# Performance work log

Measured on AMD Instinct MI355X. Metric: run time of the kernel, lower is better.

Reference implementation:

```python
"""One inference step (DEPTH=2 layers) of a conditioned hybrid decoder trunk.

Each layer: adaLN-modulated RMSNorm -> one combined input projection whose columns
are split between two parallel head groups (HGRN2 gated linear recurrence with state
expansion, 8 heads x 128; multi-scale causal pooling mixer, 4 channel groups x 256)
-> concat -> one output projection -> gated residual; then adaLN-modulated RMSNorm ->
PEER product-key single-neuron expert retrieval -> gated residual. Final adaLN RMSNorm.

Inputs:
  x_prompt   (BATCH, SEQ, D_MODEL)          new sequences, positions 0..SEQ-1
  x_sample   (DEC_BATCH, DEC_SEQ, D_MODEL)  new tokens at positions PAST_LEN..PAST_LEN+DEC_SEQ-1
  c_prompt   (BATCH, D_MODEL), c_sample (DEC_BATCH, D_MODEL)  conditioning vectors
  state_hgrn (DEPTH, DEC_BATCH, HGRN_HEADS, HGRN_HEAD_DIM, HGRN_HEAD_DIM)  recurrent matrix state
  state_pool (DEPTH, DEC_BATCH, POOL_BUF, POOL_WIDTH)  last 15 pooling-input rows
  + weights (stacked over DEPTH where per-layer).
Output tuple:
  y_prompt          (BATCH, SEQ, D_MODEL)
  y_sample          (DEC_BATCH, DEC_SEQ, D_MODEL)
  new_hgrn_prompt   (DEPTH, BATCH, HGRN_HEADS, HGRN_HEAD_DIM, HGRN_HEAD_DIM)
  new_pool_prompt   (DEPTH, BATCH, POOL_BUF, POOL_WIDTH)
  new_hgrn_sample   (DEPTH, DEC_BATCH, HGRN_HEADS, HGRN_HEAD_DIM, HGRN_HEAD_DIM)
  new_pool_sample   (DEPTH, DEC_BATCH, POOL_BUF, POOL_WIDTH)
"""
import jax, jax.numpy as jnp
from jax import lax

D_MODEL = 2048
BATCH = 4
SEQ = 2048
DEPTH = 2
DEC_BATCH = 128
DEC_SEQ = 4
PAST_LEN = 16384

HGRN_WIDTH = D_MODEL // 2
HGRN_HEAD_DIM = 128
HGRN_HEADS = HGRN_WIDTH // HGRN_HEAD_DIM
HGRN_CHUNK = 64
POOL_WIDTH = D_MODEL - HGRN_WIDTH
POOL_WINDOWS = (2, 4, 8, 16)
POOL_GROUPS = len(POOL_WINDOWS)
POOL_GROUP_DIM = POOL_WIDTH // POOL_GROUPS
POOL_BUF = max(POOL_WINDOWS) - 1
IN_PROJ_WIDTH = 4 * HGRN_WIDTH + POOL_WIDTH
PEER_HEADS = 8
PEER_N_KEYS = 128
PEER_N_EXPERTS = PEER_N_KEYS ** 2
PEER_TOPK = 16
PEER_QUERY_DIM = 256
PEER_HALF = PEER_QUERY_DIM // 2
PEER_BLOCK = 128
N_MOD = 6
EPS = 1e-6


def rmsnorm(x, g):
    xf = x.astype(jnp.float32)
    y = xf * lax.rsqrt(jnp.mean(xf * xf, axis=-1, keepdims=True) + EPS)
    return (y * g.astype(jnp.float32)).astype(x.dtype)


def modulate(x, shift, scale):
    return x * (1 + scale[:, None]) + shift[:, None]


def hgrn2_chunked(q, k, v, log_f, s0, chunk):
    """Exact per-token recurrence S_t = diag(f_t) S_{t-1} + k_t v_t^T, o_t = S_t^T q_t,
    evaluated in chunks. q,k,log_f: (B,T,H,DK); v: (B,T,H,DV); s0: (B,H,DK,DV)."""
    dt = v.dtype
    B, T, H, DK = q.shape
    DV = v.shape[-1]
    n = -(-T // chunk)
    pad = n * chunk - T

    def prep(a):
        a = jnp.pad(a.astype(jnp.float32), ((0, 0), (0, pad), (0, 0), (0, 0)))
        return a.reshape(B, n, chunk, H, a.shape[-1]).swapaxes(0, 1)

    mask = jnp.tril(jnp.ones((chunk, chunk), dtype=bool))[None, :, :, None, None]

    def step(S, inp):
        qc, kc, vc, gc = inp
        G = jnp.cumsum(gc, axis=1)
        o_inter = jnp.einsum('bthk,bhkv->bthv', qc * jnp.exp(G), S)
        diff = G[:, :, None] - G[:, None, :]
        decay = jnp.exp(jnp.where(mask, diff, -jnp.inf))
        A = jnp.einsum('bthk,bshk,btshk->bths', qc, kc, decay)
        o_intra = jnp.einsum('bths,bshv->bthv', A, vc)
        g_end = G[:, -1]
        k_dec = kc * jnp.exp(g_end[:, None] - G)
        S_new = jnp.exp(g_end)[..., None] * S + jnp.einsum('bshk,bshv->bhkv', k_dec, vc)
        return S_new, o_inter + o_intra

    S_fin, o = lax.scan(step, s0.astype(jnp.float32), (prep(q), prep(k), prep(v), prep(log_f)))
    o = o.swapaxes(0, 1).reshape(B, n * chunk, H, DV)[:, :T]
    return o.astype(dt), S_fin.astype(s0.dtype)


def multiscale_pool(v, buf, start_pos):
    """Causal trailing-window means (windows 2/4/8/16 per channel group) minus the token,
    via cumulative sums over [buf ; v]. v: (B,T,POOL_WIDTH); buf: (B,POOL_BUF,POOL_WIDTH)
    holds the rows at positions start_pos-POOL_BUF..start_pos-1 (zeros if absent)."""
    B, T, W = v.shape
    full = jnp.concatenate([buf.astype(v.dtype), v], axis=1)
    cs = jnp.pad(jnp.cumsum(full.astype(jnp.float32), axis=1), ((0, 0), (1, 0), (0, 0)))
    pos = start_pos + jnp.arange(T, dtype=jnp.int32)
    vf = v.astype(jnp.float32)
    outs = []
    for gi, w in enumerate(POOL_WINDOWS):
        sl = slice(gi * POOL_GROUP_DIM, (gi + 1) * POOL_GROUP_DIM)
        hi = cs[:, POOL_BUF + 1:POOL_BUF + 1 + T, sl]
        lo = cs[:, POOL_BUF + 1 - w:POOL_BUF + 1 - w + T, sl]
        cnt = jnp.minimum(w, pos + 1).astype(jnp.float32)
        outs.append((hi - lo) / cnt[None, :, None] - vf[..., sl])
    pooled = jnp.stack(outs, axis=2)
    return pooled, full[:, -POOL_BUF:]


def peer_ffn(h, wq, keys, u_tab, v_tab):
    """PEER: 8 heads of product-key retrieval over N = n_keys^2 single-neuron experts."""
    B, T, D = h.shape
    N = B * T
    xt = h.reshape(N, D)
    qry = (xt @ wq).reshape(N, PEER_HEADS, 2, PEER_HALF).astype(jnp.float32)
    qry = qry * lax.rsqrt(jnp.mean(qry * qry, axis=-1, keepdims=True) + EPS)
    scores = jnp.einsum('nhpd,hpkd->nhpk', qry, keys.astype(jnp.float32))
    s1, i1 = lax.top_k(scores[:, :, 0], PEER_TOPK)
    s2, i2 = lax.top_k(scores[:, :, 1], PEER_TOPK)
    cand = (s1[..., :, None] + s2[..., None, :]).reshape(N, PEER_HEADS, PEER_TOPK * PEER_TOPK)
    cidx = (i1[..., :, None] * PEER_N_KEYS + i2[..., None, :]).reshape(N, PEER_HEADS, PEER_TOPK * PEER_TOPK)
    top_s, top_pos = lax.top_k(cand, PEER_TOPK)
    eidx = jnp.take_along_axis(cidx, top_pos, axis=-1)
    gate = jax.nn.softmax(top_s, axis=-1).astype(h.dtype)
    nb = -(-N // PEER_BLOCK)
    pad = nb * PEER_BLOCK - N
    xb = jnp.pad(xt, ((0, pad), (0, 0))).reshape(nb, PEER_BLOCK, D)
    eb = jnp.pad(eidx, ((0, pad), (0, 0), (0, 0))).reshape(nb, PEER_BLOCK, PEER_HEADS, PEER_TOPK)
    gb = jnp.pad(gate, ((0, pad), (0, 0), (0, 0))).reshape(nb, PEER_BLOCK, PEER_HEADS, PEER_TOPK)

    def block(args):
        xs, es, gs = args
        u = u_tab[es]
        a = jax.nn.gelu(jnp.einsum('bd,bhkd->bhk', xs, u), approximate=False) * gs
        return jnp.einsum('bhk,bhkd->bd', a, v_tab[es])

    out = lax.map(block, (xb, eb, gb)).reshape(nb * PEER_BLOCK, D)[:N]
    return out.reshape(B, T, D)


def hybrid_layer(x, c, hgrn_state, pool_buf, start_pos, lb, w_ada, b_ada, norm1_g, norm2_g,
                 w_in, w_out, hgrn_norm_g, pool_w, pool_b, pool_scale,
                 peer_wq, peer_keys, peer_u, peer_v):
    B, T, D = x.shape
    mod = jax.nn.silu(c) @ w_ada + b_ada
    sh1, sc1, g1, sh2, sc2, g2 = jnp.split(mod, N_MOD, axis=-1)
    h = modulate(rmsnorm(x, norm1_g), sh1, sc1)
    z = h @ w_in
    zq, zf, zi, zg, zp = jnp.split(
        z, [HGRN_WIDTH, 2 * HGRN_WIDTH, 3 * HGRN_WIDTH, 4 * HGRN_WIDTH], axis=-1)

    def heads(a):
        return a.reshape(B, T, HGRN_HEADS, HGRN_HEAD_DIM)

    q = jax.nn.silu(heads(zq))
    zf32 = heads(zf).astype(jnp.float32)
    lbh = lb.reshape(HGRN_HEADS, HGRN_HEAD_DIM).astype(jnp.float32)
    log_f = jnp.logaddexp(jnp.log(lbh), jnp.log1p(-lbh) + jax.nn.log_sigmoid(zf32))
    k = (1 - lbh) * jax.nn.sigmoid(-zf32)
    o, new_state = hgrn2_chunked(q, k, heads(zi), log_f, hgrn_state, min(HGRN_CHUNK, T))
    o_a = (rmsnorm(o, hgrn_norm_g) * jax.nn.silu(heads(zg))).reshape(B, T, HGRN_WIDTH)

    pooled, new_buf = multiscale_pool(zp, pool_buf, start_pos)
    pooled = pooled.astype(x.dtype)
    o_b = (jnp.einsum('btgi,gio->btgo', pooled, pool_w)
           + pool_b.reshape(POOL_GROUPS, POOL_GROUP_DIM)) * pool_scale.reshape(POOL_GROUPS, POOL_GROUP_DIM)
    o_b = o_b.reshape(B, T, POOL_WIDTH)

    mix = jnp.concatenate([o_a, o_b], axis=-1) @ w_out
    x = x + g1[:, None] * mix

    h2 = modulate(rmsnorm(x, norm2_g), sh2, sc2)
    x = x + g2[:, None] * peer_ffn(h2, peer_wq, peer_keys, peer_u, peer_v)
    return x, new_state, new_buf


def setup_inputs(seed: int = 0) -> dict:
    key = jax.random.key(seed)
    ks = jax.random.split(key, 24)

    def nrm(k, shape, scale):
        return jax.random.normal(k, shape, jnp.float32) * scale

    D = D_MODEL
    return {
        "x_prompt": nrm(ks[0], (BATCH, SEQ, D), 1.0),
        "x_sample": nrm(ks[1], (DEC_BATCH, DEC_SEQ, D), 1.0),
        "c_prompt": nrm(ks[2], (BATCH, D), 1.0),
        "c_sample": nrm(ks[3], (DEC_BATCH, D), 1.0),
        "state_hgrn": nrm(ks[4], (DEPTH, DEC_BATCH, HGRN_HEADS, HGRN_HEAD_DIM, HGRN_HEAD_DIM), 0.2),
        "state_pool": nrm(ks[5], (DEPTH, DEC_BATCH, POOL_BUF, POOL_WIDTH), 1.0),
        "w_ada": nrm(ks[6], (DEPTH, D, N_MOD * D), 0.5 * D ** -0.5),
        "b_ada": nrm(ks[7], (DEPTH, N_MOD * D), 0.01),
        "norm1_g": 1.0 + nrm(ks[8], (DEPTH, D), 0.02),
        "norm2_g": 1.0 + nrm(ks[9], (DEPTH, D), 0.02),
        "w_in": nrm(ks[10], (DEPTH, D, IN_PROJ_WIDTH), D ** -0.5),
        "w_out": nrm(ks[11], (DEPTH, D, D), D ** -0.5),
        "lb_logits": nrm(ks[12], (DEPTH, HGRN_WIDTH), 1.0),
        "hgrn_norm_g": 1.0 + nrm(ks[13], (DEPTH, HGRN_HEAD_DIM), 0.02),
        "pool_w": nrm(ks[14], (DEPTH, POOL_GROUPS, POOL_GROUP_DIM, POOL_GROUP_DIM), POOL_GROUP_DIM ** -0.5),
        "pool_b": nrm(ks[15], (DEPTH, POOL_WIDTH), 0.01),
        "pool_scale": 1.0 + nrm(ks[16], (DEPTH, POOL_WIDTH), 0.02),
        "peer_wq": nrm(ks[17], (DEPTH, D, PEER_HEADS * PEER_QUERY_DIM), D ** -0.5),
        "peer_keys": nrm(ks[18], (DEPTH, PEER_HEADS, 2, PEER_N_KEYS, PEER_HALF), PEER_HALF ** -0.5),
        "peer_u": nrm(ks[19], (DEPTH, PEER_N_EXPERTS, D), D ** -0.5),
        "peer_v": nrm(ks[20], (DEPTH, PEER_N_EXPERTS, D), PEER_HEADS ** -0.5),
        "final_g": 1.0 + nrm(ks[21], (D,), 0.02),
        "w_ada_final": nrm(ks[22], (D, 2 * D), 0.5 * D ** -0.5),
        "b_ada_final": nrm(ks[23], (2 * D,), 0.01),
    }


def reference(x_prompt, x_sample, c_prompt, c_sample, state_hgrn, state_pool,
              w_ada, b_ada, norm1_g, norm2_g, w_in, w_out, lb_logits, hgrn_norm_g,
              pool_w, pool_b, pool_scale, peer_wq, peer_keys, peer_u, peer_v,
              final_g, w_ada_final, b_ada_final):
    lb_all = jnp.cumsum(jax.nn.softmax(lb_logits.astype(jnp.float32), axis=0), axis=0)
    lb_all = lb_all - lb_all[0:1]

    zero_state = jnp.zeros((BATCH, HGRN_HEADS, HGRN_HEAD_DIM, HGRN_HEAD_DIM), x_prompt.dtype)
    zero_buf = jnp.zeros((BATCH, POOL_BUF, POOL_WIDTH), x_prompt.dtype)

    xp, xs = x_prompt, x_sample
    sp_list, bp_list, ss_list, bs_list = [], [], [], []
    for l in range(DEPTH):
        w = (lb_all[l], w_ada[l], b_ada[l], norm1_g[l], norm2_g[l], w_in[l], w_out[l],
             hgrn_norm_g[l], pool_w[l], pool_b[l], pool_scale[l],
             peer_wq[l], peer_keys[l], peer_u[l], peer_v[l])
        xp, sp, bp = hybrid_layer(xp, c_prompt, zero_state, zero_buf, 0, *w)
        xs, ss, bs = hybrid_layer(xs, c_sample, state_hgrn[l], state_pool[l], PAST_LEN, *w)
        sp_list.append(sp)
        bp_list.append(bp)
        ss_list.append(ss)
        bs_list.append(bs)

    def final_norm(x, c):
        mod = jax.nn.silu(c) @ w_ada_final + b_ada_final
        sh, sc = jnp.split(mod, 2, axis=-1)
        return modulate(rmsnorm(x, final_g), sh, sc)

    y_prompt = final_norm(xp, c_prompt)
    y_sample = final_norm(xs, c_sample)
    return (y_prompt, y_sample, jnp.stack(sp_list), jnp.stack(bp_list), jnp.stack(ss_list), jnp.stack(bs_list))
```

## Files before the change

kernel.hip:

```cpp
#ifndef HIPEMU
#include <hip/hip_runtime.h>
#include <cstdio>
#endif
#include <stdint.h>

#ifndef CFG_PB
#define CFG_PB 4
#define CFG_SEQ 2048
#define CFG_DB 128
#endif

#ifdef HIPEMU
#define DEV inline
#define LAS
#define READLANE_I(v, l) emu_readlane((v), (l))
#define READLANE_F(v, l) emu_readlane_f((v), (l))
#define MFMA_BF16(a, b, c) emu_mfma_bf16_16x16x32((a), (b), (c))
#define MFMA_F32(a, b, c) emu_mfma_f32_16x16x4((a), (b), (c))
#define __expf expf
#define __logf logf
#else
#define DEV __device__ __forceinline__
#define LAS __attribute__((address_space(3)))
#define READLANE_I(v, l) __builtin_amdgcn_readlane((v), (l))
#define READLANE_F(v, l) __uint_as_float((unsigned)__builtin_amdgcn_readlane((int)__float_as_uint(v), (l)))
#define MFMA_BF16(a, b, c) __builtin_amdgcn_mfma_f32_16x16x32_bf16((a), (b), (c), 0, 0, 0)
#define MFMA_F32(a, b, c) __builtin_amdgcn_mfma_f32_16x16x4f32((a), (b), (c), 0, 0, 0)
#endif

typedef unsigned short bf16_t;
typedef short bf16x8 __attribute__((ext_vector_type(8)));
typedef float f32x4 __attribute__((ext_vector_type(4)));
typedef unsigned u32x4 __attribute__((ext_vector_type(4)));
typedef unsigned u32x2 __attribute__((ext_vector_type(2)));

namespace cfg {
constexpr int D = 2048, PB = CFG_PB, SEQ = CFG_SEQ, DB = CFG_DB, DSEQ = 4;
constexpr int NP = PB * SEQ, NS = DB * DSEQ, NTOK = NP + NS, MPAD = (NTOK + 255) / 256 * 256;
constexpr int NC = PB + DB;
constexpr int HH = 8, HD = 128, PW = 1024, PBUF = 15, ZW = 5120;
constexpr int NE = 16384;
constexpr int NMOD = 6 * D;
constexpr int MODW = 2 * NMOD + 2 * D;
constexpr float EPS = 1e-6f;
constexpr int NCHAIN = PB * HH;
constexpr size_t OFF_Y = 0;
constexpr size_t OFF_HP = (size_t)NTOK * D;
constexpr size_t OFF_PP = OFF_HP + (size_t)2 * PB * HH * HD * HD;
constexpr size_t OFF_HS = OFF_PP + (size_t)2 * PB * PBUF * PW;
constexpr size_t OFF_PS = OFF_HS + (size_t)2 * DB * HH * HD * HD;
constexpr size_t OUT_TOTAL = OFF_PS + (size_t)2 * DB * PBUF * PW;
}
using namespace cfg;

struct Params {
    const float *x_prompt, *x_sample, *c_prompt, *c_sample, *state_hgrn, *state_pool, *w_ada, *b_ada, *norm1_g, *norm2_g, *w_in, *w_out,
        *lb_logits, *hgrn_norm_g, *pool_w, *pool_b, *pool_scale, *peer_wq, *peer_keys, *peer_u, *peer_v, *final_g, *w_ada_final, *b_ada_final;
    float* out;
    unsigned* bar; float* modbuf; bf16_t* csil; bf16_t* wt_ada; bf16_t* wt_in; bf16_t* wt_out; bf16_t* wt_q; bf16_t* wt_pool;
    unsigned char* u8; unsigned char* v8; float* su; float* sv; float* iscu; float* part; bf16_t* hg_oin; bf16_t* hg_ds; float* hg_gam; bf16_t* hg_qh; bf16_t* hg_sc; bf16_t* hA; bf16_t* hB; bf16_t* z; bf16_t* pooled; bf16_t* cat; float* xa; float* xb; float* qry; unsigned short* eidx; float* gate; bf16_t* ab16;
    int ph_lo, ph_hi;
};

DEV float bf2f(unsigned v) { return __uint_as_float(v << 16); }
#ifdef HIPEMU
DEV unsigned f2bf(float f) { unsigned u = __float_as_uint(f); u += 0x7fffu + ((u >> 16) & 1u); return u >> 16; }
DEV unsigned pack2(float lo, float hi) { return f2bf(lo) | (f2bf(hi) << 16); }
#else
typedef float f32x2_t __attribute__((ext_vector_type(2)));
typedef __bf16 bf16x2_t __attribute__((ext_vector_type(2)));
DEV unsigned pack2(float lo, float hi) { const f32x2_t v = {lo, hi}; return __builtin_bit_cast(unsigned, __builtin_convertvector(v, bf16x2_t)); }
DEV unsigned f2bf(float f) { return (unsigned)__builtin_bit_cast(unsigned short, (__bf16)f); }
#endif
DEV float lo16(unsigned w) { return __uint_as_float(w << 16); }
DEV float hi16(unsigned w) { return __uint_as_float(w & 0xffff0000u); }
DEV float wave_sum(float v) { v += __shfl_xor(v, 32); v += __shfl_xor(v, 16); v += __shfl_xor(v, 8); v += __shfl_xor(v, 4); v += __shfl_xor(v, 2); v += __shfl_xor(v, 1); return v; }
DEV float wave_max(float v) { v = fmaxf(v, __shfl_xor(v, 32)); v = fmaxf(v, __shfl_xor(v, 16)); v = fmaxf(v, __shfl_xor(v, 8)); v = fmaxf(v, __shfl_xor(v, 4)); v = fmaxf(v, __shfl_xor(v, 2)); v = fmaxf(v, __shfl_xor(v, 1)); return v; }
DEV float sigmoidf_(float x) { return 1.0f / (1.0f + __expf(-x)); }
DEV float siluf_(float x) { return x / (1.0f + __expf(-x)); }
DEV float gelu_erf(float x) { return 0.5f * x * (1.0f + erff(x * 0.70710678118f)); }
#ifdef HIPEMU
DEV int wave_id() { return (int)(threadIdx.x >> 6); }
#else
DEV int wave_id() { return __builtin_amdgcn_readfirstlane((int)(threadIdx.x >> 6)); }
#endif
DEV int tok_batch(int t) { return t < NP ? t / SEQ : PB + (t - NP) / DSEQ; }


#ifdef HIPEMU
static inline unsigned emu_fp8_enc1(float x) {
    const unsigned sgn = x < 0.f ? 0x80u : 0u; float a = fabsf(x);
    if (!(a == a)) return 0x7fu;
    if (a >= 448.f) return sgn | 0x7eu;
    if (a < 0.015625f) { const int q = (int)rintf(a * 512.f); return sgn | (unsigned)q; }
    int e = (int)floorf(log2f(a)); if (ldexpf(1.f, e) > a) --e; if (ldexpf(1.f, e + 1) <= a) ++e;
    int m = (int)rintf((a / ldexpf(1.f, e) - 1.f) * 8.f); if (m == 8) { m = 0; ++e; }
    if (e > 8) return sgn | 0x7eu;
    return sgn | (unsigned)((e + 7) << 3) | (unsigned)m;
}
static inline float emu_fp8_dec1(unsigned b) { const float sg = (b & 0x80u) ? -1.f : 1.f; const int e = (b >> 3) & 15, m = b & 7; return sg * (e == 0 ? m * 0.001953125f : (1.f + m * 0.125f) * ldexpf(1.f, e - 7)); }
DEV unsigned fp8x4_enc(float a, float b, float c, float d) { return emu_fp8_enc1(a) | (emu_fp8_enc1(b) << 8) | (emu_fp8_enc1(c) << 16) | (emu_fp8_enc1(d) << 24); }
DEV void fp8x4_dec(unsigned w, float* o) { o[0] = emu_fp8_dec1(w & 255u); o[1] = emu_fp8_dec1((w >> 8) & 255u); o[2] = emu_fp8_dec1((w >> 16) & 255u); o[3] = emu_fp8_dec1(w >> 24); }
#define DPP_XOR1(v) __shfl((v), emu_lane() ^ 1)
#define DPP_XOR2(v) __shfl((v), emu_lane() ^ 2)
#define DPP_HMIRROR(v) __shfl((v), (emu_lane() & ~7) | (7 - (emu_lane() & 7)))
#define DPP_XOR8(v) __shfl((v), emu_lane() ^ 8)
#define DPP_RMIRROR(v) __shfl((v), (emu_lane() & ~15) | (15 - (emu_lane() & 15)))
#define WAVE_LDS_SYNC() emu_wbar()
DEV float xsum16(float a, float b) { const bool hi = (emu_lane() & 16) != 0; return (hi ? b : a) + __shfl_xor(hi ? a : b, 16); }
DEV float xsum32(float a, float b) { const bool hi = (emu_lane() & 32) != 0; return (hi ? b : a) + __shfl_xor(hi ? a : b, 32); }
#else
typedef float f32x2v_t __attribute__((ext_vector_type(2)));
DEV unsigned fp8x4_enc(float a, float b, float c, float d) { int r = __builtin_amdgcn_cvt_pk_fp8_f32(a, b, 0, false); r = __builtin_amdgcn_cvt_pk_fp8_f32(c, d, r, true); return (unsigned)r; }
DEV void fp8x4_dec(unsigned w, float* o) { const f32x2v_t lo = __builtin_amdgcn_cvt_pk_f32_fp8((int)w, false), hi = __builtin_amdgcn_cvt_pk_f32_fp8((int)w, true); o[0] = lo[0]; o[1] = lo[1]; o[2] = hi[0]; o[3] = hi[1]; }
template <int CTRL> DEV float dpp_f(float v) { return __uint_as_float((unsigned)__builtin_amdgcn_update_dpp(0, (int)__float_as_uint(v), CTRL, 0xf, 0xf, true)); }
#define DPP_XOR1(v) dpp_f<0xB1>(v)
#define DPP_XOR2(v) dpp_f<0x4E>(v)
#define DPP_HMIRROR(v) dpp_f<0x141>(v)
#define DPP_XOR8(v) dpp_f<0x128>(v)
#define DPP_RMIRROR(v) dpp_f<0x140>(v)
#define WAVE_LDS_SYNC() asm volatile("s_waitcnt lgkmcnt(0)" ::: "memory")
DEV float xsum16(float a, float b) { const u32x2 r = __builtin_amdgcn_permlane16_swap(__float_as_uint(a), __float_as_uint(b), false, false); return __uint_as_float(r[0]) + __uint_as_float(r[1]); }
DEV float xsum32(float a, float b) { const u32x2 r = __builtin_amdgcn_permlane32_swap(__float_as_uint(a), __float_as_uint(b), false, false); return __uint_as_float(r[0]) + __uint_as_float(r[1]); }
#endif
typedef float f32x2 __attribute__((ext_vector_type(2)));
#ifdef HIPEMU
DEV void fp8x4_dec2(unsigned w, f32x2& lo, f32x2& hi) { float o[4]; fp8x4_dec(w, o); lo = (f32x2){o[0], o[1]}; hi = (f32x2){o[2], o[3]}; }
#else
DEV void fp8x4_dec2(unsigned w, f32x2& lo, f32x2& hi) { lo = __builtin_amdgcn_cvt_pk_f32_fp8((int)w, false); hi = __builtin_amdgcn_cvt_pk_f32_fp8((int)w, true); }
#endif
DEV void fp8x16_dec2(u32x4 q, f32x2* o) { fp8x4_dec2(q.x, o[0], o[1]); fp8x4_dec2(q.y, o[2], o[3]); fp8x4_dec2(q.z, o[4], o[5]); fp8x4_dec2(q.w, o[6], o[7]); }
#ifdef HIPEMU
static inline unsigned emu_fp4_enc1(float x) {
    const unsigned sgn = x < 0.f ? 8u : 0u; const float a = fabsf(x);
    const unsigned c = a < 0.25f ? 0u : (a < 0.75f ? 1u : (a < 1.25f ? 2u : (a < 1.75f ? 3u : (a < 2.5f ? 4u : (a < 3.5f ? 5u : (a < 5.0f ? 6u : 7u))))));
    return sgn | c;
}
static inline float emu_fp4_dec1(unsigned n) { const float t[8] = {0.f, 0.5f, 1.f, 1.5f, 2.f, 3.f, 4.f, 6.f}; return ((n & 8u) ? -1.f : 1.f) * t[n & 7u]; }
DEV unsigned fp4x4_enc(float a, float b, float c, float d) { return emu_fp4_enc1(a) | (emu_fp4_enc1(b) << 4) | (emu_fp4_enc1(c) << 8) | (emu_fp4_enc1(d) << 12); }
DEV void fp4x8_dec2(unsigned w, f32x2* o) {
    for (int k = 0; k < 4; ++k) o[k] = (f32x2){emu_fp4_dec1((w >> (8 * k)) & 15u), emu_fp4_dec1((w >> (8 * k + 4)) & 15u)};
}
#else
DEV unsigned fp4x4_enc(float a, float b, float c, float d) { unsigned r = 0u; r = __builtin_amdgcn_cvt_scalef32_pk_fp4_f32(r, a, b, 1.0f, 0); r = __builtin_amdgcn_cvt_scalef32_pk_fp4_f32(r, c, d, 1.0f, 1); return r & 0xffffu; }
DEV void fp4x8_dec2(unsigned w, f32x2* o) {
    o[0] = __builtin_amdgcn_cvt_scalef32_pk_f32_fp4(w, 1.0f, 0); o[1] = __builtin_amdgcn_cvt_scalef32_pk_f32_fp4(w, 1.0f, 1);
    o[2] = __builtin_amdgcn_cvt_scalef32_pk_f32_fp4(w, 1.0f, 2); o[3] = __builtin_amdgcn_cvt_scalef32_pk_f32_fp4(w, 1.0f, 3);
}
#endif
DEV void fp4x32_dec2(u32x4 q, f32x2* o) { fp4x8_dec2(q.x, o); fp4x8_dec2(q.y, o + 4); fp4x8_dec2(q.z, o + 8); fp4x8_dec2(q.w, o + 12); }

namespace pg8 {
constexpr int BM = 256, BK = 64, HALF = 128, HTB = HALF * BK * 2, STAGE_BYTES = 8 * HTB, NXCD = 8, WGM = 8;
DEV int lds_byte(int r, int c) { const int st = (r >> 4) * 2 + (c >> 5), rr = r & 15, cc = c & 31, ob = rr * 64 + cc * 2; return st * 1024 + (ob ^ (((ob >> 9) & 1) << 5)); }
DEV void stage_rc(int b, int& R, int& C) { const int st = b / 1024, sb = b % 1024, swz = sb ^ (((sb >> 9) & 1) << 5); R = (st >> 1) * 16 + swz / 64; C = (st & 1) * 32 + (swz % 64) / 2; }
DEV int perm32(int rho) { const int n = rho >> 4, i = rho & 15; return 8 * (i >> 2) + 4 * n + (i & 3); }
struct Unit { int pm, pn; };
struct Gemm { const bf16_t* A; const bf16_t* Bt; int M, N, K; };
struct StaticOrder {
    int nM, nN, nwg, G, c;
    DEV void init(int M, int N, int G_, int c_) { nM = M / BM; nN = N / BM; nwg = nM * nN; G = G_; c = c_; }
    DEV bool next(int i, Unit& u) const {
        const long L = (long)i * G + c; if (L >= nwg) return false;
        int wgid = (int)L; { const int q = nwg / NXCD, r = nwg % NXCD, xcd = wgid % NXCD, off = wgid / NXCD; wgid = (xcd < r ? xcd * (q + 1) : r * (q + 1) + (xcd - r) * q) + off; }
        const int nig = WGM * nN, gid = wgid / nig, fm = gid * WGM, gsz = (nM - fm) < WGM ? (nM - fm) : WGM;
        u.pm = fm + ((wgid % nig) % gsz); u.pn = (wgid % nig) / gsz; return true;
    }
    DEV void a_ready(const Unit&) const {}
    DEV void done(const Unit&) const {}
};
struct PoolOrder {
    int G, c;
    DEV bool next(int i, Unit& u) const { const int L = i * G + c; if (L >= 4 * (MPAD / 256)) return false; u.pm = L; u.pn = L / (MPAD / 256); return true; }
    DEV void a_ready(const Unit&) const {}
    DEV void done(const Unit&) const {}
};

struct EpiF32 {
    static constexpr bool PERM = false;
    float* C; int ldc;
    DEV void operator()(const f32x4 (&acc)[2][2][4][2], const Unit& u, int wr, int wc, int fr, int fq) const {
        const int row0 = u.pm * BM + wr * 64 + fr, col0 = u.pn * BM + wc * 32 + 4 * fq;
#pragma unroll
        for (int ai = 0; ai < 2; ++ai)
#pragma unroll
            for (int m = 0; m < 4; ++m) { float* rowp = C + (size_t)(row0 + ai * HALF + m * 16) * ldc + col0;
#pragma unroll
                for (int bj = 0; bj < 2; ++bj)
#pragma unroll
                    for (int n = 0; n < 2; ++n) *(f32x4*)(rowp + bj * HALF + n * 16) = acc[ai][bj][m][n]; }
    }
};
struct EpiAda {
    static constexpr bool PERM = false;
    float* C; const float* b_ada; const float* b_fin;
    DEV void operator()(const f32x4 (&acc)[2][2][4][2], const Unit& u, int wr, int wc, int fr, int fq) const {
        const int row0 = u.pm * BM + wr * 64 + fr, col0 = u.pn * BM + wc * 32 + 4 * fq;
        const float* bias = (u.pn * BM < 2 * NMOD) ? b_ada + col0 : b_fin + (col0 - 2 * NMOD);
        f32x4 bv[2][2];
#pragma unroll
        for (int bj = 0; bj < 2; ++bj)
#pragma unroll
            for (int n = 0; n < 2; ++n) bv[bj][n] = *(const f32x4*)(bias + bj * HALF + n * 16);
#pragma unroll
        for (int ai = 0; ai < 2; ++ai)
#pragma unroll
            for (int m = 0; m < 4; ++m) { float* rowp = C + (size_t)(row0 + ai * HALF + m * 16) * MODW + col0;
#pragma unroll
                for (int bj = 0; bj < 2; ++bj)
#pragma unroll
                    for (int n = 0; n < 2; ++n) *(f32x4*)(rowp + bj * HALF + n * 16) = acc[ai][bj][m][n] + bv[bj][n]; }
    }
};
struct EpiResid {
    static constexpr bool PERM = false;
    const float* xlo; const float* xhi; const float* gmod  ; float* out;
    DEV void operator()(const f32x4 (&acc)[2][2][4][2], const Unit& u, int wr, int wc, int fr, int fq) const {
        const int row0 = u.pm * BM + wr * 64 + fr, col0 = u.pn * BM + wc * 32 + 4 * fq;
#pragma unroll
        for (int ai = 0; ai < 2; ++ai)
#pragma unroll
            for (int m = 0; m < 4; ++m) {
                const int row = row0 + ai * HALF + m * 16;
                if (row < NTOK) {
                    const float* xr = (row < NP ? xlo + (size_t)row * D : xhi + (size_t)(row - NP) * D) + col0;
                    const float* gr = gmod + (size_t)tok_batch(row) * MODW + col0;
                    float* rowp = out + (size_t)row * D + col0;
#pragma unroll
                    for (int bj = 0; bj < 2; ++bj)
#pragma unroll
                        for (int n = 0; n < 2; ++n) { const f32x4 xv = *(const f32x4*)(xr + bj * HALF + n * 16), gv = *(const f32x4*)(gr + bj * HALF + n * 16);
                            *(f32x4*)(rowp + bj * HALF + n * 16) = xv + gv * acc[ai][bj][m][n]; }
                }
            }
    }
};
struct EpiBf16 {
    static constexpr bool PERM = true;
    bf16_t* O; int ldc;
    DEV void operator()(const f32x4 (&acc)[2][2][4][2], const Unit& u, int wr, int wc, int fr, int fq) const {
        const int row0 = u.pm * BM + wr * 64 + fr, col0 = u.pn * BM + wc * 32 + 8 * fq;
#pragma unroll
        for (int ai = 0; ai < 2; ++ai)
#pragma unroll
            for (int m = 0; m < 4; ++m) { bf16_t* rowp = O + (size_t)(row0 + ai * HALF + m * 16) * ldc + col0;
#pragma unroll
                for (int bj = 0; bj < 2; ++bj) { const f32x4 v0 = acc[ai][bj][m][0], v1 = acc[ai][bj][m][1];
                    u32x4 w; w.x = pack2(v0[0], v0[1]); w.y = pack2(v0[2], v0[3]); w.z = pack2(v1[0], v1[1]); w.w = pack2(v1[2], v1[3]);
                    *(u32x4*)(rowp + bj * HALF) = w; } }
    }
};
struct EpiPool {
    static constexpr bool PERM = true;
    bf16_t* cat; const float* pb; const float* ps;
    DEV void operator()(const f32x4 (&acc)[2][2][4][2], const Unit& u, int wr, int wc, int fr, int fq) const {
        const int g = u.pn, tok0 = u.pm * BM - g * MPAD + wr * 64 + fr, col0 = g * 256 + wc * 32 + 8 * fq;
#pragma unroll
        for (int bj = 0; bj < 2; ++bj) {
            const f32x4 b0 = *(const f32x4*)(pb + col0 + bj * HALF), b1 = *(const f32x4*)(pb + col0 + bj * HALF + 4);
            const f32x4 s0 = *(const f32x4*)(ps + col0 + bj * HALF), s1 = *(const f32x4*)(ps + col0 + bj * HALF + 4);
#pragma unroll
            for (int ai = 0; ai < 2; ++ai)
#pragma unroll
                for (int m = 0; m < 4; ++m) { const int tok = tok0 + ai * HALF + m * 16;
                    if (tok < NTOK) { const f32x4 v0 = (acc[ai][bj][m][0] + b0) * s0, v1 = (acc[ai][bj][m][1] + b1) * s1;
                        u32x4 w; w.x = pack2(v0[0], v0[1]); w.y = pack2(v0[2], v0[3]); w.z = pack2(v1[0], v1[1]); w.w = pack2(v1[2], v1[3]);
                        *(u32x4*)(cat + (size_t)tok * D + 1024 + col0 + bj * HALF) = w; } }
        }
    }
};

#ifdef HIPEMU
template <class Epi, class Sched>
static void gemm_phase(unsigned char*, const Gemm g, const Sched& S, const Epi& E) {
    const int tid = threadIdx.x, wid = tid >> 6, lane = tid & 63, wr = wid >> 2, wc = wid & 3, fr = lane & 15, fq = lane >> 4;
    Unit cur;
    for (int ui = 0; S.next(ui, cur); ++ui) {
        f32x4 acc[2][2][4][2];
        for (int ai = 0; ai < 2; ++ai) for (int bj = 0; bj < 2; ++bj) for (int m = 0; m < 4; ++m) for (int n = 0; n < 2; ++n) for (int j = 0; j < 4; ++j) {
            const int row = 256 * cur.pm + 128 * ai + 64 * wr + 16 * m + fr;
            const int col = Epi::PERM ? 256 * cur.pn + 128 * bj + 32 * wc + 8 * fq + 4 * n + j : 256 * cur.pn + 128 * bj + 32 * wc + 16 * n + 4 * fq + j;
            float s = 0.f;
            if ((row % emu_row_mod) < emu_row_limit) { const float* a = emu_f32_copy(g.A, (size_t)g.M * g.K) + (size_t)row * g.K; const float* b = emu_f32_copy(g.Bt, (size_t)g.N * g.K) + (size_t)col * g.K;
                for (int k = 0; k < g.K; ++k) s += a[k] * b[k]; }
            acc[ai][bj][m][n][j] = s; }
        E(acc, cur, wr, wc, fr, fq);
    }
    __syncthreads();
}
#else
template <class Epi, class Sched>
__device__ __forceinline__ void gemm_phase(LAS unsigned char* lds, const Gemm g, const Sched& S, const Epi& E) {
    const int tid = threadIdx.x, wid = __builtin_amdgcn_readfirstlane(tid >> 6), lane = tid & 63, wr = wid >> 2, wc = wid & 3, fr = lane & 15, fq = lane >> 4;
    int K = g.K; asm volatile("" : "+s"(K));
    const int nt = K / BK;
    unsigned voffA[2], voffB[2];
#pragma unroll
    for (int i = 0; i < 2; ++i) { int R, C; stage_rc(tid * 16 + i * 8192, R, C); const int Rb = Epi::PERM ? ((R & ~31) + perm32(R & 31)) : R;
        voffA[i] = (unsigned)(R * K + C) * 2u; voffB[i] = (unsigned)(Rb * K + C) * 2u; }
    const size_t kstep = (size_t)(BK * 2);
    const size_t hstep = (size_t)HALF * K * 2;
    const size_t tstep = 2 * hstep;
    const unsigned ldsw = (unsigned)wid * 1024u;
    const int aoff = lds_byte(wr * 64 + fr, fq * 8), boff = lds_byte(wc * 32 + fr, fq * 8);
#define PG8_SA(b, h) (((b) * 2 + (h)) * HTB)
#define PG8_SB(b, h) ((4 + (b) * 2 + (h)) * HTB)
#define PG8_STAGE(bufoff, gbase, voff) do { _Pragma("unroll") for (int _i = 0; _i < 2; ++_i) \
        __builtin_amdgcn_global_load_lds((const unsigned*)((const char*)(gbase) + (voff)[_i]), (LAS unsigned*)(lds + (bufoff) + ldsw + _i * 8192), 16, 0, 0); } while (0)
#define PG8_LDA(dst, b, h) do { _Pragma("unroll") for (int m = 0; m < 4; ++m) _Pragma("unroll") for (int k = 0; k < 2; ++k) dst[m][k] = *(const LAS bf16x8*)(lds + PG8_SA(b, h) + aoff + m * 2048 + k * 1024); } while (0)
#define PG8_LDB(dst, b, h) do { _Pragma("unroll") for (int n = 0; n < 2; ++n) _Pragma("unroll") for (int k = 0; k < 2; ++k) dst[n][k] = *(const LAS bf16x8*)(lds + PG8_SB(b, h) + boff + n * 2048 + k * 1024); } while (0)
#define PG8_MMA(ai, bj, At, Bt) do { __builtin_amdgcn_s_setprio(1); _Pragma("unroll") for (int m = 0; m < 4; ++m) _Pragma("unroll") for (int n = 0; n < 2; ++n) _Pragma("unroll") for (int k = 0; k < 2; ++k) \
        acc[ai][bj][m][n] = __builtin_amdgcn_mfma_f32_16x16x32_bf16(Bt[n][k], At[m][k], acc[ai][bj][m][n], 0, 0, 0); __builtin_amdgcn_s_setprio(0); } while (0)
#define PG8_WAIT_V(n) asm volatile("s_waitcnt vmcnt(" #n ")" ::: "memory")
#define PG8_WAIT_L(n) asm volatile("s_waitcnt lgkmcnt(" #n ")" ::: "memory")
#define PG8_BAR __builtin_amdgcn_s_barrier()
#define PG8_SCHED __builtin_amdgcn_sched_barrier(0)
    Unit cur, nxt; int ui = 0;
    if (!S.next(0, cur)) return;
    f32x4 acc[2][2][4][2];
#pragma unroll
    for (int a = 0; a < 2; ++a)
#pragma unroll
        for (int b = 0; b < 2; ++b)
#pragma unroll
            for (int m = 0; m < 4; ++m)
#pragma unroll
                for (int n = 0; n < 2; ++n) acc[a][b][m][n] = (f32x4){0.f, 0.f, 0.f, 0.f};
    bf16x8 At[4][2], B0[2][2], B1[2][2];
    const char* cA = (const char*)g.A + (size_t)cur.pm * tstep; const char* cB = (const char*)g.Bt + (size_t)cur.pn * tstep;
    S.a_ready(cur);
    PG8_STAGE(PG8_SB(0, 0), cB, voffB); PG8_STAGE(PG8_SA(0, 0), cA, voffA); PG8_STAGE(PG8_SB(0, 1), cB + hstep, voffB); PG8_STAGE(PG8_SA(0, 1), cA + hstep, voffA);
    if (wr == 1) PG8_BAR;
    PG8_WAIT_V(4); PG8_BAR;
    PG8_STAGE(PG8_SB(1, 0), cB + kstep, voffB); PG8_STAGE(PG8_SA(1, 0), cA + kstep, voffA); PG8_STAGE(PG8_SB(1, 1), cB + hstep + kstep, voffB);
    PG8_WAIT_V(6); PG8_BAR;
    for (;;) {
        const bool has_next = S.next(ui + 1, nxt);
        const char* nA = has_next ? (const char*)g.A + (size_t)nxt.pm * tstep : cA; const char* nB = has_next ? (const char*)g.Bt + (size_t)nxt.pn * tstep : cB;
        for (int t = 0; t < nt; t += 2) {
            const bool last = (t == nt - 2);
            const char* a1 = cA + (size_t)(t + 1) * kstep;
            const char* a2 = last ? nA : cA + (size_t)(t + 2) * kstep; const char* b2 = last ? nB : cB + (size_t)(t + 2) * kstep;
            const char* a3 = a2 + kstep; const char* b3 = b2 + kstep;
            if (last && has_next) S.a_ready(nxt);
            PG8_LDB(B0, 0, 0); PG8_SCHED; PG8_LDA(At, 0, 0); PG8_STAGE(PG8_SA(1, 1), a1 + hstep, voffA);
            PG8_WAIT_L(8); PG8_BAR; PG8_WAIT_L(0); PG8_MMA(0, 0, At, B0); PG8_BAR; PG8_SCHED;
            PG8_LDB(B1, 0, 1); PG8_STAGE(PG8_SB(0, 0), b2, voffB);
            PG8_BAR; PG8_WAIT_L(0); PG8_MMA(0, 1, At, B1); PG8_BAR;
            PG8_LDA(At, 0, 1); PG8_STAGE(PG8_SA(0, 0), a2, voffA);
            PG8_BAR; PG8_WAIT_L(0); PG8_MMA(1, 0, At, B0); PG8_BAR; PG8_SCHED;
            PG8_STAGE(PG8_SB(0, 1), b2 + hstep, voffB);
            PG8_WAIT_V(6); PG8_BAR; PG8_MMA(1, 1, At, B1); PG8_BAR;
            PG8_LDB(B0, 1, 0); PG8_SCHED; PG8_LDA(At, 1, 0); PG8_STAGE(PG8_SA(0, 1), a2 + hstep, voffA);
            PG8_WAIT_L(8); PG8_BAR; PG8_WAIT_L(0); PG8_MMA(0, 0, At, B0); PG8_BAR; PG8_SCHED;
            PG8_LDB(B1, 1, 1); PG8_STAGE(PG8_SB(1, 0), b3, voffB);
            PG8_BAR; PG8_WAIT_L(0); PG8_MMA(0, 1, At, B1); PG8_BAR;
            PG8_LDA(At, 1, 1); PG8_STAGE(PG8_SA(1, 0), a3, voffA);
            PG8_BAR; PG8_WAIT_L(0); PG8_MMA(1, 0, At, B0); PG8_BAR; PG8_SCHED;
            PG8_STAGE(PG8_SB(1, 1), b3 + hstep, voffB);
            PG8_WAIT_V(6); PG8_BAR; PG8_MMA(1, 1, At, B1); PG8_BAR;
        }
        { int tz = threadIdx.x; asm volatile("" : "+v"(tz)); const int wz = tz >> 6, lz = tz & 63;
          E(acc, cur, wz >> 2, wz & 3, lz & 15, lz >> 4); } S.done(cur);
        if (!has_next) break;
#pragma unroll
        for (int a = 0; a < 2; ++a)
#pragma unroll
            for (int b = 0; b < 2; ++b)
#pragma unroll
                for (int m = 0; m < 4; ++m)
#pragma unroll
                    for (int n = 0; n < 2; ++n) acc[a][b][m][n] = (f32x4){0.f, 0.f, 0.f, 0.f};
        cur = nxt; cA = nA; cB = nB; ++ui;
    }
    PG8_WAIT_V(0);
    if (wr == 0) PG8_BAR;
    PG8_BAR;
#undef PG8_SA
#undef PG8_SB
#undef PG8_STAGE
#undef PG8_LDA
#undef PG8_LDB
#undef PG8_MMA
#undef PG8_WAIT_V
#undef PG8_WAIT_L
#undef PG8_BAR
#undef PG8_SCHED
}
#endif
}

constexpr int MBIG = (NP / 256) * 256;
template <class F> DEV void small_gemm(const bf16_t* A, const bf16_t* Bt, int K, unsigned char* lds, const F& f) {
    const int tid = threadIdx.x, lane = tid & 63, w = tid >> 6, g = lane >> 4, c16 = lane & 15;
    const int tiles_m = (NTOK - MBIG + 63) / 64, ntiles = tiles_m * 32, kw = K / 8;
    float* part = (float*)lds;
    for (int tl = blockIdx.x; tl < ntiles; tl += gridDim.x) {
        const int r0 = MBIG + (tl / 32) * 64, n0 = (tl % 32) * 64;
        f32x4 acc[4][4];
#pragma unroll
        for (int i = 0; i < 4; ++i)
#pragma unroll
            for (int j = 0; j < 4; ++j) acc[i][j] = (f32x4){0.f, 0.f, 0.f, 0.f};
        for (int k0 = w * kw; k0 < (w + 1) * kw; k0 += 128) {
            bf16x8 af[4][4], bfr[4][4];
#pragma unroll
            for (int u = 0; u < 4; ++u)
#pragma unroll
                for (int i = 0; i < 4; ++i) { int arow = r0 + 16 * i + c16; if (arow >= MPAD) arow = MPAD - 1;
                    af[u][i] = *(const bf16x8*)(A + (size_t)arow * K + k0 + 32 * u + 8 * g); bfr[u][i] = *(const bf16x8*)(Bt + (size_t)(n0 + 16 * i + c16) * K + k0 + 32 * u + 8 * g); }
#pragma unroll
            for (int u = 0; u < 4; ++u)
#pragma unroll
                for (int i = 0; i < 4; ++i)
#pragma unroll
                    for (int j = 0; j < 4; ++j) acc[i][j] = MFMA_BF16(af[u][i], bfr[u][j], acc[i][j]);
        }
#pragma unroll
        for (int i = 0; i < 4; ++i)
#pragma unroll
            for (int j = 0; j < 4; ++j)
#pragma unroll
                for (int r = 0; r < 4; ++r) part[(w * 64 + 16 * i + 4 * g + r) * 68 + 16 * j + c16] = acc[i][j][r];
        __syncthreads();
        {
            const int row = tid >> 3, c8 = (tid & 7) * 8; f32x4 s0 = (f32x4){0.f, 0.f, 0.f, 0.f}, s1 = s0;
#pragma unroll
            for (int ww = 0; ww < 8; ++ww) { s0 += *(const f32x4*)(part + (ww * 64 + row) * 68 + c8); s1 += *(const f32x4*)(part + (ww * 64 + row) * 68 + c8 + 4); }
            if (r0 + row < NTOK) f(r0 + row, n0 + c8, s0, s1);
        }
        __syncthreads();
    }
}
struct SmallResid { const float* xlo; const float* xhi; const float* gmod; float* out;
    DEV void operator()(int row, int col, f32x4 v0, f32x4 v1) const { const float* xr = (row < NP ? xlo + (size_t)row * D : xhi + (size_t)(row - NP) * D) + col; const float* gr = gmod + (size_t)tok_batch(row) * MODW + col;
        float* o = out + (size_t)row * D + col; *(f32x4*)o = *(const f32x4*)xr + *(const f32x4*)gr * v0; *(f32x4*)(o + 4) = *(const f32x4*)(xr + 4) + *(const f32x4*)(gr + 4) * v1; } };
struct SmallF32 { float* out; DEV void operator()(int row, int col, f32x4 v0, f32x4 v1) const { float* o = out + (size_t)row * D + col; *(f32x4*)o = v0; *(f32x4*)(o + 4) = v1; } };

DEV void transpose_tile(const float* src, int ld_src, bf16_t* dst, int ld_dst, float* tile) {
    const int tid = threadIdx.x;
#pragma unroll
    for (int i = 0; i < 2; ++i) { const int idx = tid + i * 512, r = idx >> 4, c4 = idx & 15; const f32x4 v = *(const f32x4*)(src + (size_t)r * ld_src + c4 * 4);
        float* t = tile + r * 65 + c4 * 4; t[0] = v[0]; t[1] = v[1]; t[2] = v[2]; t[3] = v[3]; }
    __syncthreads();
    const int n = tid >> 3, kg = tid & 7; const float* t = tile + (kg * 8) * 65 + n;
    u32x4 w; w.x = pack2(t[0], t[65]); w.y = pack2(t[2 * 65], t[3 * 65]); w.z = pack2(t[4 * 65], t[5 * 65]); w.w = pack2(t[6 * 65], t[7 * 65]);
    *(u32x4*)(dst + (size_t)n * ld_dst + kg * 8) = w;
    __syncthreads();
}
DEV int cvt_job_tiles(int j) { const int K = j < 9 ? 2048 : 256; const int N = j < 2 ? NMOD : (j == 2 ? 2 * D : (j < 5 ? ZW : (j < 9 ? D : 256))); return (K / 64) * (N / 64); }
constexpr int TBL_SLOT = 10240, TBL_VP1 = 4 * NE - 2 * TBL_SLOT;
DEV int gemm_in_idle_blocks() { const int nwg = (MPAD / 256) * (ZW / 256), G = (int)gridDim.x, rounds = (nwg + G - 1) / G, full = nwg - (rounds - 1) * G; return G - full; }
DEV bool tbl_deferred() { return gemm_in_idle_blocks() >= 32; }
DEV void table_row_to_fp8(const Params& p, int vr, int lane) {
    const int l = vr / (2 * NE), which = (vr % (2 * NE)) / NE, e = vr % NE, rr = l * NE + e;
    const float* src = (which ? p.peer_v : p.peer_u) + (size_t)rr * D;
    f32x4 v[8]; float am = 0.f;
#pragma unroll
    for (int k = 0; k < 8; ++k) { v[k] = *(const f32x4*)(src + 4 * lane + 256 * k); am = fmaxf(am, fmaxf(fmaxf(fabsf(v[k][0]), fabsf(v[k][1])), fmaxf(fabsf(v[k][2]), fabsf(v[k][3])))); }
    am = wave_max(am);
    if (which == 0) {
        unsigned char* tab = p.u8 + (size_t)l * NE * D;
        const float sc = am > 0.f ? 224.0f / am : 1.0f;
#pragma unroll
        for (int k = 0; k < 8; ++k) *(unsigned*)(tab + ((size_t)(2 * k + (lane >> 5)) * NE + e) * 128 + 4 * (lane & 31)) = fp8x4_enc(v[k][0] * sc, v[k][1] * sc, v[k][2] * sc, v[k][3] * sc);
        if (lane == 0) p.su[rr] = am > 0.f ? am * (1.0f / 224.0f) : 1.0f;
    } else {
        unsigned char* tab = p.v8 + (size_t)l * NE * (D / 2);
        const float sc = am > 0.f ? 6.0f / am : 1.0f;
#pragma unroll
        for (int k = 0; k < 8; ++k) *(unsigned short*)(tab + ((size_t)k * NE + e) * 128 + 2 * lane) = (unsigned short)fp4x4_enc(v[k][0] * sc, v[k][1] * sc, v[k][2] * sc, v[k][3] * sc);
        if (lane == 0) p.sv[rr] = am > 0.f ? am * (1.0f / 6.0f) : 1.0f;
    }
}
DEV void phase_tbl_slot(const Params& p, int l) {
    const int idle = gemm_in_idle_blocks(), first = (int)gridDim.x - idle;
    if (idle < 32 || (int)blockIdx.x < first) return;
    const int gw = ((int)blockIdx.x - first) * 8 + wave_id(), nw = idle * 8, lo = TBL_VP1 + l * TBL_SLOT;
    for (int vr = lo + gw; vr < lo + TBL_SLOT; vr += nw) table_row_to_fp8(p, vr, threadIdx.x & 63);
}
DEV void phase_convert(const Params& p, unsigned char* lds, int part) {
    float* tile = (float*)lds;
    const int tid = threadIdx.x;
    const int q_lo = part == 0 ? 0 : 3, q_hi = part == 0 ? 3 : 17;
    int total = 0;
#pragma unroll
    for (int q = 0; q < 17; ++q) if (q >= q_lo && q < q_hi) total += cvt_job_tiles(q);
    for (int tl = blockIdx.x; tl < total; tl += gridDim.x) {
        int j = 0, loc = 0, base = 0;
#pragma unroll
        for (int q = 0; q < 17; ++q) if (q >= q_lo && q < q_hi) { const int cnt = cvt_job_tiles(q); if (tl >= base && tl < base + cnt) { j = q; loc = tl - base; } base += cnt; }
        const float* src; bf16_t* dst; int K = 2048, N;
        if (j < 2) { N = NMOD; src = p.w_ada + (size_t)j * 2048 * NMOD; dst = p.wt_ada + (size_t)j * NMOD * 2048; }
        else if (j == 2) { N = 2 * D; src = p.w_ada_final; dst = p.wt_ada + (size_t)2 * NMOD * 2048; }
        else if (j < 5) { N = ZW; src = p.w_in + (size_t)(j - 3) * 2048 * ZW; dst = p.wt_in + (size_t)(j - 3) * ZW * 2048; }
        else if (j < 7) { N = D; src = p.w_out + (size_t)(j - 5) * D * D; dst = p.wt_out + (size_t)(j - 5) * D * D; }
        else if (j < 9) { N = D; src = p.peer_wq + (size_t)(j - 7) * D * D; dst = p.wt_q + (size_t)(j - 7) * D * D; }
        else { K = 256; N = 256; src = p.pool_w + (size_t)(j - 9) * 65536; dst = p.wt_pool + (size_t)(j - 9) * 65536; }
        const int ntn = N / 64, kt = loc / ntn, nt = loc % ntn;
        transpose_tile(src + (size_t)kt * 64 * N + nt * 64, N, dst + (size_t)nt * 64 * K + kt * 64, K, tile);
    }
    const size_t gt = (size_t)blockIdx.x * 512 + tid, gs = (size_t)gridDim.x * 512;
    if (part == 1) {
        constexpr int NADA = MODW / 256;
        const int vend = tbl_deferred() ? TBL_VP1 : 4 * NE, R1 = (vend / 8) * 7;
        const bool uneven = (int)gridDim.x > NADA + 16;
        for (int seg = 0; seg < 2; ++seg) {
            int gw, nw, r_lo, r_hi;
            if (!uneven) { if (seg) break; gw = blockIdx.x * 8 + wave_id(); nw = gridDim.x * 8; r_lo = 0; r_hi = vend; }
            else if (seg == 0) { gw = blockIdx.x * 8 + wave_id(); nw = gridDim.x * 8; r_lo = 0; r_hi = R1; }
            else { if ((int)blockIdx.x < NADA) break; gw = ((int)blockIdx.x - NADA) * 8 + wave_id(); nw = ((int)gridDim.x - NADA) * 8; r_lo = R1; r_hi = vend; }
            for (int vr = r_lo + gw; vr < r_hi; vr += nw) table_row_to_fp8(p, vr, tid & 63);
        }
    }
    if (part == 0) for (size_t i = gt; i < (size_t)256 * D / 8; i += gs) {
        const int row = (int)(i / (D / 8)), c8 = (int)(i % (D / 8)) * 8; u32x4 w = (u32x4){0u, 0u, 0u, 0u};
        if (row < NC) { const float* s = (row < PB ? p.c_prompt + (size_t)row * D : p.c_sample + (size_t)(row - PB) * D) + c8;
            const f32x4 a = *(const f32x4*)s, b = *(const f32x4*)(s + 4);
            w.x = pack2(siluf_(a[0]), siluf_(a[1])); w.y = pack2(siluf_(a[2]), siluf_(a[3])); w.z = pack2(siluf_(b[0]), siluf_(b[1])); w.w = pack2(siluf_(b[2]), siluf_(b[3])); }
        *(u32x4*)(p.csil + i * 8) = w;
    }
}

DEV void phase_norm(const Params& p, const float* xlo, const float* xhi, const float* gn, int sh_off, int sc_off, bf16_t* obf, float* of32) {
    const int lane = threadIdx.x & 63, gw = blockIdx.x * 8 + wave_id(), nw = gridDim.x * 8;
    for (int t = gw; t < NTOK; t += nw) {
        const float* xr = t < NP ? xlo + (size_t)t * D : xhi + (size_t)(t - NP) * D;
        const float* mrow = p.modbuf + (size_t)tok_batch(t) * MODW;
        f32x4 v[8]; float ss = 0.f;
#pragma unroll
        for (int c = 0; c < 4; ++c) { const int col = c * 512 + lane * 8; v[2 * c] = *(const f32x4*)(xr + col); v[2 * c + 1] = *(const f32x4*)(xr + col + 4);
#pragma unroll
            for (int j = 0; j < 4; ++j) ss += v[2 * c][j] * v[2 * c][j] + v[2 * c + 1][j] * v[2 * c + 1][j]; }
        ss = wave_sum(ss);
        const float rstd = rsqrtf(ss * (1.0f / D) + EPS);
#pragma unroll
        for (int c = 0; c < 4; ++c) { const int col = c * 512 + lane * 8; f32x4 y[2];
#pragma unroll
            for (int q = 0; q < 2; ++q) { const f32x4 g4 = *(const f32x4*)(gn + col + 4 * q), sc = *(const f32x4*)(mrow + sc_off + col + 4 * q), sh = *(const f32x4*)(mrow + sh_off + col + 4 * q);
                y[q] = (v[2 * c + q] * rstd) * g4 * (sc + 1.0f) + sh; }
            if (obf) { u32x4 w; w.x = pack2(y[0][0], y[0][1]); w.y = pack2(y[0][2], y[0][3]); w.z = pack2(y[1][0], y[1][1]); w.w = pack2(y[1][2], y[1][3]); *(u32x4*)(obf + (size_t)t * D + col) = w; }
            else { *(f32x4*)(of32 + (size_t)t * D + col) = y[0]; *(f32x4*)(of32 + (size_t)t * D + col + 4) = y[1]; }
        }
    }
}

namespace hg {
constexpr int QS = 136, VS = 72;
constexpr int O_QT = 0, O_QH = O_QT + 64 * QS * 2, O_KT = O_QH + 64 * QS * 2, O_KDT = O_KT + 160 * QS * 2, O_VT = O_KDT + 128 * VS * 2,
              O_AB = O_VT + 128 * VS * 2, O_GS = O_AB + 64 * VS * 2, O_END = O_GS + 4 * 128 * 4;
constexpr int OS = 132;
static_assert(O_END <= 163840 - 64, "HGRN LDS layout too large");
constexpr int NCHUNK = SEQ / 64, NUNIT = PB * HH * NCHUNK;
}
DEV int kt_rowbase(int i) { return i == 0 ? 0 : (i == 1 ? 16 : (i == 2 ? 48 : 96)); }

DEV void hgrn_pre_unit(const Params& p, int l, int unit, unsigned char* lds) {
    using namespace hg;
    const int tid = threadIdx.x, lane = tid & 63, w = tid >> 6, g = lane >> 4, c16 = lane & 15;
    const int c = unit % NCHUNK, bh = unit / NCHUNK, b = bh / HH, h = bh % HH;
    bf16_t* Qt = (bf16_t*)(lds + O_QT); bf16_t* Qh = (bf16_t*)(lds + O_QH); bf16_t* Kt = (bf16_t*)(lds + O_KT);
    bf16_t* Kdt = (bf16_t*)(lds + O_KDT); bf16_t* Vt = (bf16_t*)(lds + O_VT); bf16_t* Ab = (bf16_t*)(lds + O_AB); float* Gs = (float*)(lds + O_GS);
    const int kk = tid & 127, sj = tid >> 7;
    float lbv = 0.f;
    if (l > 0) lbv = sigmoidf_(p.lb_logits[HH * HD + h * HD + kk] - p.lb_logits[h * HD + kk]);
    const float oml = 1.0f - lbv;
    for (int i = tid; i < 64 * VS / 2; i += 512) ((unsigned*)Ab)[i] = 0u;
    const size_t row0 = (size_t)b * SEQ + c * 64;
    float Gl[16], qv[16], kv[16];
    {
        const bf16_t* zr = p.z + (row0 + sj * 16) * ZW + h * HD + kk;
        unsigned short zq16[16], zf16[16], zi16[16];
#pragma unroll
        for (int s = 0; s < 16; ++s) { zq16[s] = zr[(size_t)s * ZW]; zf16[s] = zr[(size_t)s * ZW + 1024]; zi16[s] = zr[(size_t)s * ZW + 2048]; }
        float run = 0.f; unsigned vpk[8];
#pragma unroll
        for (int s = 0; s < 16; ++s) {
            const float zq = bf2f(zq16[s]), zf = fminf(fmaxf(bf2f(zf16[s]), -80.f), 80.f);
            const float e = __expf(-zf), sg = 1.0f / (1.0f + e);
            const float f = lbv + oml * sg;
            run += __logf(f); Gl[s] = run;
            kv[s] = oml * (e * sg);
            qv[s] = siluf_(zq);
            if (s & 1) vpk[s >> 1] |= (unsigned)zi16[s] << 16; else vpk[s >> 1] = zi16[s];
        }
        Gs[sj * 128 + kk] = run;
        *(u32x4*)(Vt + kk * VS + sj * 16) = (u32x4){vpk[0], vpk[1], vpk[2], vpk[3]}; *(u32x4*)(Vt + kk * VS + sj * 16 + 8) = (u32x4){vpk[4], vpk[5], vpk[6], vpk[7]};
    }
    __syncthreads();
    float Gend;
    {
        const float g0 = Gs[kk], g1 = Gs[128 + kk], g2 = Gs[256 + kk], g3 = Gs[384 + kk];
        float Gb[4]; Gb[0] = 0.f; Gb[1] = g0; Gb[2] = g0 + g1; Gb[3] = g0 + g1 + g2; Gend = Gb[3] + g3;
        const float Gbj = sj == 0 ? Gb[0] : (sj == 1 ? Gb[1] : (sj == 2 ? Gb[2] : Gb[3]));
        const float eGb = __expf(Gbj);
        unsigned kd[8]; unsigned qh[8];
#pragma unroll
        for (int s = 0; s < 16; ++s) {
            const int t = sj * 16 + s;
            const float q1 = qv[s] * __expf(Gl[s]);
            Qt[t * QS + kk] = (bf16_t)f2bf(q1);
            const unsigned qhv = f2bf(q1 * eGb);
            Qh[t * QS + kk] = (bf16_t)qhv;
#pragma unroll
            for (int i = 0; i < 4; ++i) if (i >= sj) Kt[(kt_rowbase(i) + t) * QS + kk] = (bf16_t)f2bf(kv[s] * __expf(fminf(Gb[i] - Gbj - Gl[s], 60.f)));
            const unsigned kdv = f2bf(kv[s] * __expf(Gend - Gbj - Gl[s]));
            if (s & 1) kd[s >> 1] |= kdv << 16; else kd[s >> 1] = kdv;
        }
        *(u32x4*)(Kdt + kk * VS + sj * 16) = (u32x4){kd[0], kd[1], kd[2], kd[3]}; *(u32x4*)(Kdt + kk * VS + sj * 16 + 8) = (u32x4){kd[4], kd[5], kd[6], kd[7]};
        if (sj == 0) p.hg_gam[(size_t)unit * HD + kk] = __expf(Gend);
    }
    __syncthreads();
    {
        const int t = tid >> 3, part = tid & 7;
        const u32x4 a = *(const u32x4*)(Qh + t * QS + 16 * part), b2 = *(const u32x4*)(Qh + t * QS + 16 * part + 8);
        bf16_t* dst = p.hg_qh + (row0 + t) * 1024 + h * HD + 16 * part; *(u32x4*)dst = a; *(u32x4*)(dst + 8) = b2;
    }
    for (int blk = w; blk < 10; blk += 8) {
        int bi, bjj;
        if (blk == 0) { bi = 0; bjj = 0; } else if (blk < 3) { bi = 1; bjj = blk - 1; } else if (blk < 6) { bi = 2; bjj = blk - 3; } else { bi = 3; bjj = blk - 6; }
        f32x4 acc = (f32x4){0.f, 0.f, 0.f, 0.f};
#pragma unroll
        for (int ks = 0; ks < 4; ++ks) {
            const bf16x8 a = *(const bf16x8*)(Qt + (16 * bi + c16) * QS + 32 * ks + 8 * g);
            const bf16x8 bb = *(const bf16x8*)(Kt + (kt_rowbase(bi) + 16 * bjj + c16) * QS + 32 * ks + 8 * g);
            acc = MFMA_BF16(a, bb, acc);
        }
#pragma unroll
        for (int r = 0; r < 4; ++r) { const int tl = 4 * g + r; float v = acc[r]; if (bi == bjj && c16 > tl) v = 0.f; Ab[(16 * bi + tl) * VS + 16 * bjj + c16] = (bf16_t)f2bf(v); }
    }
    __syncthreads();
    {
        u32x2* oin = (u32x2*)(p.hg_oin + (size_t)unit * 64 * 128);
#pragma unroll
        for (int tt = 0; tt < 4; ++tt) {
            f32x4 acc = (f32x4){0.f, 0.f, 0.f, 0.f};
#pragma unroll
            for (int ks = 0; ks < 2; ++ks) {
                const bf16x8 a = *(const bf16x8*)(Ab + (16 * tt + c16) * VS + 32 * ks + 8 * g);
                const bf16x8 bb = *(const bf16x8*)(Vt + (16 * w + c16) * VS + 32 * ks + 8 * g);
                acc = MFMA_BF16(a, bb, acc);
            }
            oin[(tt * 8 + w) * 64 + lane] = (u32x2){pack2(acc[0], acc[1]), pack2(acc[2], acc[3])};
        }
        u32x2* ds = (u32x2*)(p.hg_ds + (size_t)unit * 128 * 128);
#pragma unroll
        for (int vt = 0; vt < 8; ++vt) {
            f32x4 acc = (f32x4){0.f, 0.f, 0.f, 0.f};
#pragma unroll
            for (int ks = 0; ks < 2; ++ks) {
                const bf16x8 a = *(const bf16x8*)(Kdt + (16 * w + c16) * VS + 32 * ks + 8 * g);
                const bf16x8 bb = *(const bf16x8*)(Vt + (16 * vt + c16) * VS + 32 * ks + 8 * g);
                acc = MFMA_BF16(a, bb, acc);
            }
            ds[(w * 8 + vt) * 64 + lane] = (u32x2){pack2(acc[0], acc[1]), pack2(acc[2], acc[3])};
        }
    }
    __syncthreads();
}

DEV void hgrn_scan_unit(const Params& p, int l, int su) {
    using namespace hg;
    const int tid = threadIdx.x, lane = tid & 63, w = tid >> 6, g = lane >> 4, c16 = lane & 15;
    const int vt = su % 8, bh = su / 8, b = bh / HH, h = bh % HH;
    f32x4 S = (f32x4){0.f, 0.f, 0.f, 0.f};
    constexpr int CB = NCHUNK < 16 ? NCHUNK : 16;
    static_assert(NCHUNK % CB == 0, "chunk batch");
    for (int c0 = 0; c0 < NCHUNK; c0 += CB) {
        u32x2 dw[CB]; f32x4 gm[CB];
#pragma unroll
        for (int i = 0; i < CB; ++i) { const size_t unit = (size_t)bh * NCHUNK + c0 + i;
            dw[i] = ((const u32x2*)(p.hg_ds + unit * 128 * 128))[(w * 8 + vt) * 64 + lane]; gm[i] = *(const f32x4*)(p.hg_gam + unit * HD + 16 * w + 4 * g); }
#pragma unroll
        for (int i = 0; i < CB; ++i) { const size_t unit = (size_t)bh * NCHUNK + c0 + i;
            u32x2 sw; sw.x = pack2(S[0], S[1]); sw.y = pack2(S[2], S[3]);
            *(u32x2*)(p.hg_sc + (unit * 128 + 16 * vt + c16) * 128 + 16 * w + 4 * g) = sw;
            const f32x4 d = (f32x4){lo16(dw[i].x), hi16(dw[i].x), lo16(dw[i].y), hi16(dw[i].y)};
            S = S * gm[i] + d; }
    }
    float* so = p.out + OFF_HP + ((size_t)(l * PB + b) * HH + h) * HD * HD;
#pragma unroll
    for (int r = 0; r < 4; ++r) so[(size_t)(16 * w + 4 * g + r) * HD + 16 * vt + c16] = S[r];
}

DEV void hgrn_post_unit(const Params& p, int l, int unit, unsigned char* lds) {
    using namespace hg;
    const int tid = threadIdx.x, lane = tid & 63, w = tid >> 6, g = lane >> 4, c16 = lane & 15;
    const int c = unit % NCHUNK, bh = unit / NCHUNK, b = bh / HH, h = bh % HH;
    float* Ob = (float*)lds;
    const size_t row0 = (size_t)b * SEQ + c * 64;
    const u32x2* oin = (const u32x2*)(p.hg_oin + (size_t)unit * 64 * 128);
    u32x2 ow[4];
#pragma unroll
    for (int tt = 0; tt < 4; ++tt) ow[tt] = oin[(tt * 8 + w) * 64 + lane];
    bf16x8 bfr[4], af[4][4];
    if (c > 0) {
#pragma unroll
        for (int ks = 0; ks < 4; ++ks) bfr[ks] = *(const bf16x8*)(p.hg_sc + ((size_t)unit * 128 + 16 * w + c16) * 128 + 32 * ks + 8 * g);
#pragma unroll
        for (int tt = 0; tt < 4; ++tt)
#pragma unroll
            for (int ks = 0; ks < 4; ++ks) af[tt][ks] = *(const bf16x8*)(p.hg_qh + (row0 + 16 * tt + c16) * 1024 + h * HD + 32 * ks + 8 * g);
    }
    const bf16_t* zgp = p.z + (row0 + (tid >> 3)) * ZW + 3072 + h * HD + 16 * (tid & 7);
    const u32x4 za = *(const u32x4*)zgp, zc = *(const u32x4*)(zgp + 8);
    f32x4 acc[4];
#pragma unroll
    for (int tt = 0; tt < 4; ++tt) acc[tt] = (f32x4){lo16(ow[tt].x), hi16(ow[tt].x), lo16(ow[tt].y), hi16(ow[tt].y)};
    if (c > 0) {
#pragma unroll
        for (int tt = 0; tt < 4; ++tt)
#pragma unroll
            for (int ks = 0; ks < 4; ++ks) acc[tt] = MFMA_BF16(af[tt][ks], bfr[ks], acc[tt]);
    }
#pragma unroll
    for (int tt = 0; tt < 4; ++tt)
#pragma unroll
        for (int r = 0; r < 4; ++r) Ob[(16 * tt + 4 * g + r) * OS + 16 * w + c16] = acc[tt][r];
    __syncthreads();
    {
        const int t = tid >> 3, part = tid & 7; const size_t row = row0 + t;
        float ov[16]; float ss = 0.f;
#pragma unroll
        for (int q = 0; q < 4; ++q) { const f32x4 x = *(const f32x4*)(Ob + t * OS + 16 * part + 4 * q); ov[4 * q] = x[0]; ov[4 * q + 1] = x[1]; ov[4 * q + 2] = x[2]; ov[4 * q + 3] = x[3];
            ss += x[0] * x[0] + x[1] * x[1] + x[2] * x[2] + x[3] * x[3]; }
        ss += __shfl_xor(ss, 1); ss += __shfl_xor(ss, 2); ss += __shfl_xor(ss, 4);
        const float rstd = rsqrtf(ss * (1.0f / HD) + EPS);
        const unsigned zw[8] = {za.x, za.y, za.z, za.w, zc.x, zc.y, zc.z, zc.w};
        const float* gn = p.hgrn_norm_g + l * HD + 16 * part;
        unsigned ow[8];
#pragma unroll
        for (int q = 0; q < 8; ++q) { const float a0 = ov[2 * q] * rstd * gn[2 * q] * siluf_(lo16(zw[q])), a1 = ov[2 * q + 1] * rstd * gn[2 * q + 1] * siluf_(hi16(zw[q])); ow[q] = pack2(a0, a1); }
        bf16_t* dst = p.cat + row * D + h * HD + 16 * part;
        *(u32x4*)dst = (u32x4){ow[0], ow[1], ow[2], ow[3]}; *(u32x4*)(dst + 8) = (u32x4){ow[4], ow[5], ow[6], ow[7]};
    }
    __syncthreads();
}

DEV void hgrn_sample_unit(const Params& p, int l, int unit, unsigned char* lds) {
    const int tid = threadIdx.x, lane = tid & 63, w = tid >> 6;
    const int b = unit / HH, h = unit % HH;
    float* fS = (float*)lds; float* kS = fS + 512; float* qS = kS + 512; float* vS = qS + 512; float* red = vS + 512; float* part = red + 4 * 4 * 128;
    const int r0 = NP + b * DSEQ;
    {
        const int t = tid >> 7, kk = tid & 127; const bf16_t* zr = p.z + (size_t)(r0 + t) * ZW + h * HD + kk;
        float lbv = 0.f; if (l > 0) lbv = sigmoidf_(p.lb_logits[HH * HD + h * HD + kk] - p.lb_logits[h * HD + kk]);
        const float zq = bf2f(zr[0]), zf = fminf(fmaxf(bf2f(zr[1024]), -80.f), 80.f), zi = bf2f(zr[2048]);
        const float e = __expf(-zf), sg = 1.0f / (1.0f + e);
        fS[tid] = lbv + (1.0f - lbv) * sg; kS[tid] = (1.0f - lbv) * (e * sg); qS[tid] = siluf_(zq); vS[tid] = zi;
    }
    const int v = tid & 127, kq = tid >> 7;
    const float* s0 = p.state_hgrn + ((size_t)(l * DB + b) * HH + h) * HD * HD + (size_t)(32 * kq) * HD + v;
    float S[32];
#pragma unroll
    for (int i = 0; i < 32; ++i) S[i] = s0[(size_t)i * HD];
    __syncthreads();
#pragma unroll
    for (int t = 0; t < 4; ++t) {
        const float vv = vS[t * 128 + v]; float po = 0.f;
#pragma unroll
        for (int i = 0; i < 32; ++i) { const int kk = t * 128 + 32 * kq + i; S[i] = fS[kk] * S[i] + kS[kk] * vv; po += qS[kk] * S[i]; }
        red[(t * 4 + kq) * 128 + v] = po;
    }
    float* so = p.out + OFF_HS + ((size_t)(l * DB + b) * HH + h) * HD * HD + (size_t)(32 * kq) * HD + v;
#pragma unroll
    for (int i = 0; i < 32; ++i) so[(size_t)i * HD] = S[i];
    __syncthreads();
    {
        const int t = tid >> 7; const float o = red[(t * 4 + 0) * 128 + v] + red[(t * 4 + 1) * 128 + v] + red[(t * 4 + 2) * 128 + v] + red[(t * 4 + 3) * 128 + v];
        const float ss = wave_sum(o * o);
        if (lane == 0) part[w] = ss;
        __syncthreads();
        const float tot = part[2 * t] + part[2 * t + 1];
        const float rstd = rsqrtf(tot * (1.0f / HD) + EPS);
        const float zg = bf2f(p.z[(size_t)(r0 + t) * ZW + 3072 + h * HD + v]);
        p.cat[(size_t)(r0 + t) * D + h * HD + v] = (bf16_t)f2bf(o * rstd * p.hgrn_norm_g[l * HD + v] * siluf_(zg));
    }
    __syncthreads();
}

DEV void pool_pre_unit(const Params& p, int l, int unit) {
    const int tid = threadIdx.x, tk = tid >> 7, cg = tid & 127, c = cg * 8, gi = cg >> 5, wnd = 2 << gi;
    const int r = unit * 4 + tk;
    if (r >= NTOK) return;
    f32x2 sum[4] = {{0.f, 0.f}, {0.f, 0.f}, {0.f, 0.f}, {0.f, 0.f}}; float cur[8];
    float cnt;
    if (r < NP) {
        const int t = r % SEQ; const int n = (wnd < t + 1) ? wnd : (t + 1); cnt = (float)n;
        u32x4 q[16];
#pragma unroll
        for (int j = 0; j < 16; ++j) q[j] = (j < n) ? *(const u32x4*)(p.z + (size_t)(r - j) * ZW + 4096 + c) : (u32x4){0u, 0u, 0u, 0u};
#pragma unroll
        for (int j = 0; j < 16; ++j) { sum[0] += (f32x2){lo16(q[j].x), hi16(q[j].x)}; sum[1] += (f32x2){lo16(q[j].y), hi16(q[j].y)}; sum[2] += (f32x2){lo16(q[j].z), hi16(q[j].z)}; sum[3] += (f32x2){lo16(q[j].w), hi16(q[j].w)}; }
        cur[0] = lo16(q[0].x); cur[1] = hi16(q[0].x); cur[2] = lo16(q[0].y); cur[3] = hi16(q[0].y); cur[4] = lo16(q[0].z); cur[5] = hi16(q[0].z); cur[6] = lo16(q[0].w); cur[7] = hi16(q[0].w);
        if (t >= SEQ - PBUF) { float* o = p.out + OFF_PP + ((size_t)(l * PB + r / SEQ) * PBUF + (t - (SEQ - PBUF))) * PW + c;
            *(f32x4*)o = (f32x4){cur[0], cur[1], cur[2], cur[3]}; *(f32x4*)(o + 4) = (f32x4){cur[4], cur[5], cur[6], cur[7]}; }
    } else {
        const int bb = (r - NP) / DSEQ, t = (r - NP) % DSEQ; cnt = (float)wnd;
        const float* sp = p.state_pool + (size_t)(l * DB + bb) * PBUF * PW + c;
        u32x4 q[4]; f32x4 sa[15], sb[15];
#pragma unroll
        for (int j = 0; j < 4; ++j) q[j] = (j <= t && j < wnd) ? *(const u32x4*)(p.z + (size_t)(NP + bb * DSEQ + t - j) * ZW + 4096 + c) : (u32x4){0u, 0u, 0u, 0u};
#pragma unroll
        for (int j = 1; j < 16; ++j) {
            const int back = j - t;
            const bool use = (back >= 1) && (j < wnd);
            const float* srow = sp + (size_t)(PBUF - (use ? back : 1)) * PW;
            sa[j - 1] = use ? *(const f32x4*)srow : (f32x4){0.f, 0.f, 0.f, 0.f}; sb[j - 1] = use ? *(const f32x4*)(srow + 4) : (f32x4){0.f, 0.f, 0.f, 0.f};
        }
#pragma unroll
        for (int j = 0; j < 4; ++j) { sum[0] += (f32x2){lo16(q[j].x), hi16(q[j].x)}; sum[1] += (f32x2){lo16(q[j].y), hi16(q[j].y)}; sum[2] += (f32x2){lo16(q[j].z), hi16(q[j].z)}; sum[3] += (f32x2){lo16(q[j].w), hi16(q[j].w)}; }
#pragma unroll
        for (int j = 0; j < 15; ++j) { sum[0] += (f32x2){sa[j][0], sa[j][1]}; sum[1] += (f32x2){sa[j][2], sa[j][3]}; sum[2] += (f32x2){sb[j][0], sb[j][1]}; sum[3] += (f32x2){sb[j][2], sb[j][3]}; }
        cur[0] = lo16(q[0].x); cur[1] = hi16(q[0].x); cur[2] = lo16(q[0].y); cur[3] = hi16(q[0].y); cur[4] = lo16(q[0].z); cur[5] = hi16(q[0].z); cur[6] = lo16(q[0].w); cur[7] = hi16(q[0].w);
        float* ob = p.out + OFF_PS + (size_t)(l * DB + bb) * PBUF * PW + c;
        { float* o = ob + (size_t)(11 + t) * PW; *(f32x4*)o = (f32x4){cur[0], cur[1], cur[2], cur[3]}; *(f32x4*)(o + 4) = (f32x4){cur[4], cur[5], cur[6], cur[7]}; }
        for (int i = t; i < 11; i += 4) { const float* s2 = sp + (size_t)(4 + i) * PW; float* o = ob + (size_t)i * PW; *(f32x4*)o = *(const f32x4*)s2; *(f32x4*)(o + 4) = *(const f32x4*)(s2 + 4); }
    }
    const float inv = 1.0f / cnt;
    u32x4 w; w.x = pack2(sum[0][0] * inv - cur[0], sum[0][1] * inv - cur[1]); w.y = pack2(sum[1][0] * inv - cur[2], sum[1][1] * inv - cur[3]);
    w.z = pack2(sum[2][0] * inv - cur[4], sum[2][1] * inv - cur[5]); w.w = pack2(sum[3][0] * inv - cur[6], sum[3][1] * inv - cur[7]);
    *(u32x4*)(p.pooled + ((size_t)gi * MPAD + r) * 256 + (c & 255)) = w;
}

#ifndef PROBE_SUB
#define PROBE_SUB 0
#endif
DEV void phase_mix1(const Params& p, int l, unsigned char* lds) {
    for (int rep = 0; rep < (PROBE_SUB == 1 ? 2 : 1); ++rep) for (int u = blockIdx.x; u < hg::NUNIT; u += gridDim.x) hgrn_pre_unit(p, l, u, lds);
    for (int rep = 0; rep < (PROBE_SUB == 2 ? 2 : 1); ++rep) for (int u = blockIdx.x; u < DB * HH; u += gridDim.x) hgrn_sample_unit(p, l, u, lds);
    for (int rep = 0; rep < (PROBE_SUB == 3 ? 2 : 1); ++rep) for (int u = blockIdx.x; u < (NTOK + 3) / 4; u += gridDim.x) pool_pre_unit(p, l, u);
}
DEV void phase_mix2(const Params& p, int l) { for (int u = blockIdx.x; u < PB * HH * 8; u += gridDim.x) hgrn_scan_unit(p, l, u); }
DEV void phase_mix3(const Params& p, int l, unsigned char* lds) { for (int u = blockIdx.x; u < hg::NUNIT; u += gridDim.x) hgrn_post_unit(p, l, u, lds); }

#ifdef HIPEMU
#define MBCNT(mask) __builtin_popcountll((mask) & ((1ull << emu_lane()) - 1ull))
#define POPC64(m) __builtin_popcountll(m)
#else
#define MBCNT(mask) ((int)__builtin_amdgcn_mbcnt_hi((unsigned)((mask) >> 32), __builtin_amdgcn_mbcnt_lo((unsigned)(mask), 0u)))
#define POPC64(m) __popcll(m)
#endif
DEV unsigned fkey(float f) { const unsigned u = __float_as_uint(f); return u ^ ((unsigned)((int)u >> 31) | 0x80000000u); }
DEV unsigned long long lowest_n_bits(unsigned long long m, int n) { unsigned long long r = 0ull; while (n > 0 && m) { const unsigned long long b = m & (~m + 1ull); r |= b; m ^= b; --n; } return r; }
#ifdef HIPEMU
#define DPPU_XOR1(v) __shfl((v), emu_lane() ^ 1)
#define DPPU_XOR2(v) __shfl((v), emu_lane() ^ 2)
#define DPPU_HMIRROR(v) __shfl((v), (emu_lane() & ~7) | (7 - (emu_lane() & 7)))
#else
template <int CTRL> DEV unsigned dpp_u(unsigned v) { return (unsigned)__builtin_amdgcn_update_dpp(0, (int)v, CTRL, 0xf, 0xf, true); }
#define DPPU_XOR1(v) dpp_u<0xB1>(v)
#define DPPU_XOR2(v) dpp_u<0x4E>(v)
#define DPPU_HMIRROR(v) dpp_u<0x141>(v)
#endif
template <int GL> DEV unsigned group_sum(unsigned c) { c += DPPU_XOR1(c); c += DPPU_XOR2(c); if (GL == 8) c += DPPU_HMIRROR(c); return c; }
template <int GL> DEV unsigned group_or(unsigned c) { c |= DPPU_XOR1(c); c |= DPPU_XOR2(c); if (GL == 8) c |= DPPU_HMIRROR(c); return c; }
template <int GL> DEV float group_maxf(float v) { v = fmaxf(v, DPP_XOR1(v)); v = fmaxf(v, DPP_XOR2(v)); if (GL == 8) v = fmaxf(v, DPP_HMIRROR(v)); return v; }
template <int GL> DEV float group_sumf(float v) { v += DPP_XOR1(v); v += DPP_XOR2(v); if (GL == 8) v += DPP_HMIRROR(v); return v; }
DEV unsigned bytesum(unsigned w) { return (w * 0x01010101u) >> 24; }
template <int GL> DEV unsigned group_excl_prefix(unsigned c, int sub) {
    const unsigned sh = 8u * (unsigned)(sub & 3);
    unsigned wlo = (GL == 4 || sub < 4) ? (c << sh) : 0u, whi = (GL == 8 && sub >= 4) ? (c << sh) : 0u;
    wlo = group_or<GL>(wlo);
    unsigned r;
    if (GL == 4) r = bytesum(wlo & ((1u << sh) - 1u));
    else { whi = group_or<GL>(whi); r = sub < 4 ? bytesum(wlo & ((1u << sh) - 1u)) : bytesum(wlo) + bytesum(whi & ((1u << sh) - 1u)); }
    return r;
}
DEV float fkey_inv(unsigned k) { return __uint_as_float((k & 0x80000000u) ? (k ^ 0x80000000u) : ~k); }
template <int NK> DEV unsigned count_above(const unsigned (&k)[NK], unsigned t) {
    unsigned c[4] = {0u, 0u, 0u, 0u};
#pragma unroll
    for (int i = 0; i < NK; ++i) c[i & 3] += (k[i] > t) ? 1u : 0u;
    return (c[0] + c[1]) + (c[2] + c[3]);
}
template <int GL, int NK> DEV unsigned group_top16(const unsigned (&k)[NK], bool active, int sub, unsigned& pos0) {
    unsigned mxk = 0u;
#pragma unroll
    for (int i = 0; i < NK; ++i) mxk = k[i] > mxk ? k[i] : mxk;
    { unsigned o = DPPU_XOR1(mxk); mxk = o > mxk ? o : mxk; o = DPPU_XOR2(mxk); mxk = o > mxk ? o : mxk; if (GL == 8) { o = DPPU_HMIRROR(mxk); mxk = o > mxk ? o : mxk; } }
    unsigned L0 = mxk > 0x01000000u ? mxk - 0x01000000u : 0u, c0 = group_sum<GL>(count_above<NK>(k, L0));
    unsigned L = c0 > 16u ? L0 + 1u : 0u, R = active ? mxk : 0u, cR = 0u;
    if (!active) L = 0u;
    if (c0 == 16u && active) { L = L0; R = L0; cR = 16u; }
    for (;;) {
        if (__ballot(L < R) == 0ull) break;
        const unsigned mid = L + ((R - L) >> 1);
        const unsigned c = group_sum<GL>(count_above<NK>(k, mid));
        const bool le = c <= 16u, hit = c == 16u;
        R = le ? mid : R; cR = le ? c : cR; L = hit ? mid : (le ? L : mid + 1u);
    }
    unsigned mask = 0u;
#pragma unroll
    for (int i = 0; i < NK; ++i) mask |= (k[i] > R) ? (1u << i) : 0u;
    const unsigned need = 16u - cR;
    if (__ballot(active && need > 0u) != 0ull) {
        unsigned eqm = 0u;
#pragma unroll
        for (int i = 0; i < NK; ++i) eqm |= (k[i] == R) ? (1u << i) : 0u;
        const unsigned eqc = (unsigned)__builtin_popcount(eqm), before = group_excl_prefix<GL>(eqc, sub);
        unsigned take = need > before ? need - before : 0u; if (take > eqc) take = eqc;
        if (!active) take = 0u;
        while (take > 0u) { const unsigned b = eqm & (~eqm + 1u); mask |= b; eqm ^= b; --take; }
    }
    if (!active) mask = 0u;
    pos0 = group_excl_prefix<GL>((unsigned)__builtin_popcount(mask), sub);
    return mask;
}
#ifdef HIPEMU
template <int J> DEV unsigned row_bcast_u(unsigned v) { return __shfl(v, (emu_lane() & ~15) | J); }
#else
template <int J> DEV unsigned row_bcast_u(unsigned v) { return (unsigned)__builtin_amdgcn_update_dpp(0, (int)v, 0x150 + J, 0xf, 0xf, true); }
#endif
template <int J> struct RowRank { static DEV unsigned run(unsigned v, int l16) { const unsigned b = row_bcast_u<J>(v); return (((b > v) || (b == v && J < l16)) ? 1u : 0u) + RowRank<J - 1>::run(v, l16); } };
template <> struct RowRank<-1> { static DEV unsigned run(unsigned, int) { return 0u; } };
struct CandTab { unsigned char ij[56]; };
DEV CandTab make_cand_tab() { CandTab t{}; int n = 0; for (int i = 0; i < 16; ++i) for (int j = 0; j < 16 / (i + 1); ++j) t.ij[n++] = (unsigned char)(i * 16 + j); for (; n < 56; ++n) t.ij[n] = 255; return t; }
constexpr int SEL_NT = 4;
constexpr int SEL_RS = 144;
DEV void select_step(const Params& p, int l, int tt0, int tstride, int ntile, int h, unsigned char* lds, const bf16x8 (&kh)[2][4], const bf16x8 (&kl)[2][4]) {
    const int tid = threadIdx.x, lane = tid & 63, w = tid >> 6, g = lane >> 4, c16 = lane & 15;
    constexpr int NTK = SEL_NT * 16;
    constexpr int QRS = 264;
    bf16_t* qh = (bf16_t*)lds;
    bf16_t* ql = qh + NTK * QRS;
    float* sc = (float*)(ql + NTK * QRS);
    float* ts = sc + 2 * NTK * SEL_RS;
    int* ti = (int*)(ts + 2 * NTK * 16);
    unsigned char* ctab = (unsigned char*)(ti + 2 * NTK * 16);
    if (tid == 0) { const CandTab t = make_cand_tab(); for (int n = 0; n < 56; ++n) ctab[n] = t.ij[n]; }
#pragma unroll
    for (int k = 0; k < SEL_NT; ++k) {
        const int tk = tid >> 5, part = tid & 31; const int tok = (tt0 + k * tstride) * 16 + tk;
        f32x4 a = (f32x4){0.f, 0.f, 0.f, 0.f}, b2 = a;
        if (k < ntile && tok < NTOK) { const float* q = p.qry + (size_t)tok * D + h * 256 + part * 8; a = *(const f32x4*)q; b2 = *(const f32x4*)(q + 4); }
        float ss = a[0] * a[0] + a[1] * a[1] + a[2] * a[2] + a[3] * a[3] + b2[0] * b2[0] + b2[1] * b2[1] + b2[2] * b2[2] + b2[3] * b2[3];
        ss += __shfl_xor(ss, 1); ss += __shfl_xor(ss, 2); ss += __shfl_xor(ss, 4); ss += __shfl_xor(ss, 8);
        const float rn = rsqrtf(ss * (1.0f / 128.0f) + EPS);
        const float v[8] = {a[0] * rn, a[1] * rn, a[2] * rn, a[3] * rn, b2[0] * rn, b2[1] * rn, b2[2] * rn, b2[3] * rn};
        unsigned hi[4], lo[4];
#pragma unroll
        for (int j = 0; j < 4; ++j) { hi[j] = pack2(v[2 * j], v[2 * j + 1]); lo[j] = pack2(v[2 * j] - lo16(hi[j]), v[2 * j + 1] - hi16(hi[j])); }
        *(u32x4*)(qh + (k * 16 + tk) * QRS + part * 8) = (u32x4){hi[0], hi[1], hi[2], hi[3]}; *(u32x4*)(ql + (k * 16 + tk) * QRS + part * 8) = (u32x4){lo[0], lo[1], lo[2], lo[3]};
    }
    __syncthreads();
    for (int k = 0; k < ntile; ++k) {
#pragma unroll
        for (int ph = 0; ph < 2; ++ph) {
            f32x4 acc = (f32x4){0.f, 0.f, 0.f, 0.f};
#pragma unroll
            for (int ks = 0; ks < 4; ++ks) {
                const bf16x8 ah = *(const bf16x8*)(qh + (k * 16 + c16) * QRS + ph * 128 + 32 * ks + 8 * g), al = *(const bf16x8*)(ql + (k * 16 + c16) * QRS + ph * 128 + 32 * ks + 8 * g);
                acc = MFMA_BF16(al, kh[ph][ks], acc); acc = MFMA_BF16(ah, kl[ph][ks], acc); acc = MFMA_BF16(ah, kh[ph][ks], acc);
            }
            const int kidx = 16 * w + c16;
#pragma unroll
            for (int r = 0; r < 4; ++r) sc[(ph * NTK + k * 16 + 4 * g + r) * SEL_RS + (kidx >> 5) * 36 + (kidx & 31)] = acc[r];
        }
    }
    __syncthreads();
    {
        const int row = tid >> 2, sub = tid & 3; const bool active = ((row % NTK) >> 4) < ntile;
        unsigned k[32];
#pragma unroll
        for (int i4 = 0; i4 < 8; ++i4) { const f32x4 v = *(const f32x4*)(sc + row * SEL_RS + sub * 36 + 4 * i4); k[4 * i4] = fkey(v[0]); k[4 * i4 + 1] = fkey(v[1]); k[4 * i4 + 2] = fkey(v[2]); k[4 * i4 + 3] = fkey(v[3]); }
        unsigned pos; const unsigned mask = group_top16<4, 32>(k, active, sub, pos);
#pragma unroll
        for (int i = 0; i < 32; ++i) if ((mask >> i) & 1u) { if (pos < 16u) { ts[row * 16 + pos] = fkey_inv(k[i]); ti[row * 16 + pos] = 32 * sub + i; } ++pos; }
    }
    __syncthreads();
    {
        float v4[4]; int i4[4]; unsigned rk[4];
#pragma unroll
        for (int r = 0; r < (2 * NTK) / 32; ++r) { const int row = (tid >> 4) + 32 * r; v4[r] = ts[row * 16 + (tid & 15)]; i4[r] = ti[row * 16 + (tid & 15)]; }
#pragma unroll
        for (int r = 0; r < (2 * NTK) / 32; ++r) rk[r] = RowRank<15>::run(fkey(v4[r]), tid & 15);
        __syncthreads();
#pragma unroll
        for (int r = 0; r < (2 * NTK) / 32; ++r) { const int row = (tid >> 4) + 32 * r; ts[row * 16 + rk[r]] = v4[r]; ti[row * 16 + rk[r]] = i4[r]; }
    }
    __syncthreads();
    {
        const int tk = tid >> 3, sub = tid & 7; const bool active = (tk >> 4) < ntile;
        unsigned k[7]; unsigned cij[7];
#pragma unroll
        for (int q = 0; q < 7; ++q) { cij[q] = ctab[7 * sub + q]; const bool ok = cij[q] != 255u;
            k[q] = ok ? fkey(ts[tk * 16 + (cij[q] >> 4)] + ts[(NTK + tk) * 16 + (cij[q] & 15u)]) : 0u; }
        unsigned pos; const unsigned mask = group_top16<8, 7>(k, active, sub, pos);
        u32x2* lst = (u32x2*)sc;
#pragma unroll
        for (int q = 0; q < 7; ++q) if ((mask >> q) & 1u) { if (pos < 16u) lst[tk * 16 + pos] = (u32x2){__float_as_uint(fkey_inv(k[q])), (unsigned)(ti[tk * 16 + (cij[q] >> 4)] * 128 + ti[(NTK + tk) * 16 + (cij[q] & 15u)])}; ++pos; }
    }
    __syncthreads();
#pragma unroll
    for (int r = 0; r < NTK / 32; ++r) {
        const int tk = (tid >> 4) + 32 * r, slot = tid & 15; const int tok = (tt0 + (tk >> 4) * tstride) * 16 + (tk & 15);
        const u32x2 en = ((const u32x2*)sc)[tk * 16 + slot];
        const float v = __uint_as_float(en.x); const int e = (int)en.y;
        float mx = v; mx = fmaxf(mx, DPP_XOR1(mx)); mx = fmaxf(mx, DPP_XOR2(mx)); mx = fmaxf(mx, DPP_HMIRROR(mx)); mx = fmaxf(mx, DPP_RMIRROR(mx));
        const float ex = __expf(v - mx);
        float sm = ex; sm += DPP_XOR1(sm); sm += DPP_XOR2(sm); sm += DPP_HMIRROR(sm); sm += DPP_RMIRROR(sm);
        if ((tk >> 4) < ntile && tok < NTOK) { const size_t o = (size_t)tok * 128 + h * 16 + slot;
            p.eidx[o] = (unsigned short)e; p.gate[o] = ex / sm; }
    }
    __syncthreads();
}
DEV void phase_select(const Params& p, int l, unsigned char* lds) {
    const int ntt = (NTOK + 15) / 16, lane = threadIdx.x & 63, w = threadIdx.x >> 6, g = lane >> 4, c16 = lane & 15;
    const bool fixed = (gridDim.x % 8u) == 0u;
    const int nq = fixed ? (int)(gridDim.x >> 3) : 1;
    for (int hh = 0; hh < (fixed ? 1 : 8); ++hh) {
        const int h = fixed ? (int)(blockIdx.x & 7) : hh;
        bf16x8 kh[2][4], kl[2][4];
#pragma unroll
        for (int ph = 0; ph < 2; ++ph)
#pragma unroll
            for (int ks = 0; ks < 4; ++ks) { const float* kr = p.peer_keys + ((size_t)((l * 8 + h) * 2 + ph) * 128 + 16 * w + c16) * 128 + 32 * ks + 8 * g;
                const f32x4 a = *(const f32x4*)kr, b2 = *(const f32x4*)(kr + 4); const float v[8] = {a[0], a[1], a[2], a[3], b2[0], b2[1], b2[2], b2[3]};
                u32x4 hi, lo; unsigned hw[4], lw[4];
#pragma unroll
                for (int j = 0; j < 4; ++j) { hw[j] = pack2(v[2 * j], v[2 * j + 1]); lw[j] = pack2(v[2 * j] - lo16(hw[j]), v[2 * j + 1] - hi16(hw[j])); }
                hi = (u32x4){hw[0], hw[1], hw[2], hw[3]}; lo = (u32x4){lw[0], lw[1], lw[2], lw[3]};
                kh[ph][ks] = __builtin_bit_cast(bf16x8, hi); kl[ph][ks] = __builtin_bit_cast(bf16x8, lo); }
        const int first = fixed ? (int)(blockIdx.x >> 3) : (int)blockIdx.x, stride = fixed ? nq : (int)gridDim.x;
        for (int tt0 = first; tt0 < ntt; tt0 += SEL_NT * stride) {
            int ntile = 0;
#pragma unroll
            for (int k = 0; k < SEL_NT; ++k) if (tt0 + k * stride < ntt) ntile = k + 1;
            select_step(p, l, tt0, stride, ntile, h, lds, kh, kl);
        }
    }
}

constexpr int PEER_TB = 272;
struct PeerDeal { int xs_first, xs_step, t_begin, t_end; };
DEV PeerDeal peer_deal() {
    PeerDeal d; const bool sl = (gridDim.x % 8u) == 0u;
    const int nranks = sl ? (int)(gridDim.x >> 3) : (int)gridDim.x, rank = sl ? (int)(blockIdx.x >> 3) : (int)blockIdx.x, tpr = (NTOK + nranks - 1) / nranks;
    d.xs_first = sl ? (int)(blockIdx.x & 7) : 0; d.xs_step = sl ? 8 : 1; d.t_begin = rank * tpr; d.t_end = d.t_begin + tpr < NTOK ? d.t_begin + tpr : NTOK;
    return d;
}
struct PeerTok { u32x4 e0, e1, ha, hb; };
DEV void peer_fetch_u(const Params& p, int t, int c0, int g8, PeerTok& k) {
    const u32x4* ep = (const u32x4*)(p.eidx + (size_t)t * 128 + 16 * g8); k.e0 = ep[0]; k.e1 = ep[1];
    k.ha = *(const u32x4*)(p.hB + (size_t)t * D + c0); k.hb = *(const u32x4*)(p.hB + (size_t)t * D + c0 + 8);
}
DEV void phase_peer_u(const Params& p, int l, unsigned char* lds) {
    const int lane = threadIdx.x & 63, w = wave_id(), j8 = lane & 7, g8 = lane >> 3;
    const bool b2 = (j8 & 4) != 0, b1 = (j8 & 2) != 0, b0 = (j8 & 1) != 0;
    const PeerDeal dl = peer_deal();
    const unsigned char* U = p.u8 + (size_t)l * NE * D;
    float* lp = (float*)lds;
    for (int xs = dl.xs_first; xs < 8; xs += dl.xs_step)
    for (int t0 = dl.t_begin; t0 < dl.t_end; t0 += PEER_TB) {
        const int nb = dl.t_end - t0 < PEER_TB ? dl.t_end - t0 : PEER_TB;
        for (int ch = 0; ch < 2; ++ch) {
            const int c0 = 256 * xs + 128 * ch + 16 * j8;
            const unsigned char* Us = U + (size_t)(2 * xs + ch) * NE * 128; const unsigned joff = 16u * (unsigned)j8;
            PeerTok nx; if (w < nb) peer_fetch_u(p, t0 + w, c0, g8, nx);
            for (int tk = w; tk < nb; tk += 8) {
                const int t = t0 + tk;
                const PeerTok cu = nx;
                const unsigned ew[8] = {cu.e0.x, cu.e0.y, cu.e0.z, cu.e0.w, cu.e1.x, cu.e1.y, cu.e1.z, cu.e1.w}; unsigned ev[16];
#pragma unroll
                for (int i = 0; i < 8; ++i) { ev[2 * i] = ew[i] & 0xffffu; ev[2 * i + 1] = ew[i] >> 16; }
                u32x4 q[16];
#pragma unroll
                for (int i = 0; i < 16; ++i) q[i] = *(const u32x4*)(Us + (ev[i] * 128u + joff));
                if (tk + 8 < nb) peer_fetch_u(p, t + 8, c0, g8, nx);
                const u32x4 ha = cu.ha, hb = cu.hb;
                const f32x2 hf[8] = {{lo16(ha.x), hi16(ha.x)}, {lo16(ha.y), hi16(ha.y)}, {lo16(ha.z), hi16(ha.z)}, {lo16(ha.w), hi16(ha.w)}, {lo16(hb.x), hi16(hb.x)}, {lo16(hb.y), hi16(hb.y)}, {lo16(hb.z), hi16(hb.z)}, {lo16(hb.w), hi16(hb.w)}};
                float ps[16];
#pragma unroll
                for (int i = 0; i < 16; ++i) { f32x2 dq[8]; fp8x16_dec2(q[i], dq); f32x2 a = dq[0] * hf[0];
#pragma unroll
                    for (int k = 1; k < 8; ++k) a = __builtin_elementwise_fma(dq[k], hf[k], a);
                    ps[i] = a[0] + a[1]; }
                float q8[8], q4[4], q2[2];
#pragma unroll
                for (int k = 0; k < 8; ++k) { const float keep = b2 ? ps[8 + k] : ps[k], send = b2 ? ps[k] : ps[8 + k]; q8[k] = keep + DPP_HMIRROR(send); }
#pragma unroll
                for (int k = 0; k < 4; ++k) { const float keep = b1 ? q8[4 + k] : q8[k], send = b1 ? q8[k] : q8[4 + k]; q4[k] = keep + DPP_XOR2(send); }
#pragma unroll
                for (int k = 0; k < 2; ++k) { const float keep = b0 ? q4[2 + k] : q4[k], send = b0 ? q4[k] : q4[2 + k]; q2[k] = keep + DPP_XOR1(send); }
                float* lrow = lp + tk * 128 + 16 * g8 + 2 * j8;
                if (ch == 0) { lrow[0] = q2[0]; lrow[1] = q2[1]; }
                else { float* dst = p.part + ((size_t)t * 8 + xs) * 128 + 16 * g8 + 2 * j8; *(f32x2*)dst = (f32x2){q2[0] + lrow[0], q2[1] + lrow[1]}; }
            }
        }
    }
}
DEV void phase_peer_c(const Params& p, int l) {
    const size_t n = (size_t)NTOK * 128, gs = (size_t)gridDim.x * 512;
    for (size_t i = (size_t)blockIdx.x * 512 + threadIdx.x; i < n; i += gs) {
        const size_t t = i >> 7; const int pr = (int)(i & 127); float sacc = 0.f;
        const int e = p.eidx[i]; const float su = p.su[l * NE + e], sv = p.sv[l * NE + e], gt = p.gate[i];
#pragma unroll
        for (int x = 0; x < 8; ++x) sacc += p.part[(t * 8 + x) * 128 + pr];
        p.ab16[i] = (bf16_t)f2bf(gelu_erf(sacc * su) * gt * sv);
    }
}
struct PeerTokV { u32x4 e0, e1, a0, a1; f32x4 x1, g2; };
DEV void peer_fetch_v(const Params& p, int l, int t, int col, int g8, PeerTokV& k) {
    const u32x4* ep = (const u32x4*)(p.eidx + (size_t)t * 128 + 16 * g8); k.e0 = ep[0]; k.e1 = ep[1];
    const u32x4* ap = (const u32x4*)(p.ab16 + (size_t)t * 128 + 16 * g8); k.a0 = ap[0]; k.a1 = ap[1];
    k.x1 = *(const f32x4*)(p.xa + (size_t)t * D + col); k.g2 = *(const f32x4*)(p.modbuf + (size_t)tok_batch(t) * MODW + l * NMOD + 5 * D + col);
}
DEV void phase_peer_v(const Params& p, int l, unsigned char* lds) {
    const int lane = threadIdx.x & 63, w = wave_id(), j8 = lane & 7, g8 = lane >> 3;
    const bool b3 = (g8 & 1) != 0, b4 = (g8 & 2) != 0, b5 = (g8 & 4) != 0;
    const PeerDeal dl = peer_deal();
    const unsigned char* V = p.v8 + (size_t)l * NE * (D / 2);
    for (int xs = dl.xs_first; xs < 8; xs += dl.xs_step) {
        const int col = 256 * xs + 32 * j8 + (b3 ? 16 : 0) + (b4 ? 8 : 0) + (b5 ? 4 : 0);
        const unsigned char* Vs = V + (size_t)xs * NE * 128; const unsigned joff = 16u * (unsigned)j8;
        PeerTokV nx; if (dl.t_begin + w < dl.t_end) peer_fetch_v(p, l, dl.t_begin + w, col, g8, nx);
        for (int t = dl.t_begin + w; t < dl.t_end; t += 8) {
            const PeerTokV cu = nx;
            const unsigned ew[8] = {cu.e0.x, cu.e0.y, cu.e0.z, cu.e0.w, cu.e1.x, cu.e1.y, cu.e1.z, cu.e1.w}; unsigned ev[16];
#pragma unroll
            for (int i = 0; i < 8; ++i) { ev[2 * i] = ew[i] & 0xffffu; ev[2 * i + 1] = ew[i] >> 16; }
            u32x4 q[16];
#pragma unroll
            for (int i = 0; i < 16; ++i) q[i] = *(const u32x4*)(Vs + (ev[i] * 128u + joff));
            if (t + 8 < dl.t_end) peer_fetch_v(p, l, t + 8, col, g8, nx);
            const unsigned aw[8] = {cu.a0.x, cu.a0.y, cu.a0.z, cu.a0.w, cu.a1.x, cu.a1.y, cu.a1.z, cu.a1.w}; float av[16];
#pragma unroll
            for (int i = 0; i < 8; ++i) { av[2 * i] = lo16(aw[i]); av[2 * i + 1] = hi16(aw[i]); }
            f32x2 acc2[16];
#pragma unroll
            for (int k = 0; k < 16; ++k) acc2[k] = (f32x2){0.f, 0.f};
#pragma unroll
            for (int i = 0; i < 16; ++i) { f32x2 dq[16]; fp4x32_dec2(q[i], dq); const f32x2 a2v = (f32x2){av[i], av[i]};
#pragma unroll
                for (int k = 0; k < 16; ++k) acc2[k] = __builtin_elementwise_fma(a2v, dq[k], acc2[k]); }
            float acc[32];
#pragma unroll
            for (int k = 0; k < 16; ++k) { acc[2 * k] = acc2[k][0]; acc[2 * k + 1] = acc2[k][1]; }
            float q16[16], q8[8], q4[4];
#pragma unroll
            for (int k = 0; k < 16; ++k) { const float keep = b3 ? acc[16 + k] : acc[k], send = b3 ? acc[k] : acc[16 + k]; q16[k] = keep + DPP_XOR8(send); }
#pragma unroll
            for (int k = 0; k < 8; ++k) q8[k] = xsum16(q16[k], q16[8 + k]);
#pragma unroll
            for (int k = 0; k < 4; ++k) q4[k] = xsum32(q8[k], q8[4 + k]);
            f32x4 o;
#pragma unroll
            for (int k = 0; k < 4; ++k) o[k] = cu.x1[k] + cu.g2[k] * q4[k];
            *(f32x4*)(p.xb + (size_t)t * D + col) = o;
        }
    }
}

constexpr int N_PHASES = 27;
DEV int phase_class(int k) { return k < 2 ? k : (k == 26 ? 14 : 2 + (k - 2) % 12); }
#ifndef HIPEMU
#define XB_TMO      128
#define XB_XCNT(j)  (256  + 64 * (j))
#define XB_XSUB(j)  (1280 + 64 * (j))
#define XB_XGEN(j)  (2304 + 64 * (j))
#define XB_TOP      3328
#define XB_TOPGEN   3392
#define XCD_BAR_WORDS 3456
#define XB_SPIN_CAP (1u << 22)
__device__ __forceinline__ unsigned xb_ld(unsigned* p)              { return __hip_atomic_load(p, __ATOMIC_RELAXED, __HIP_MEMORY_SCOPE_AGENT); }
__device__ __forceinline__ unsigned xb_add(unsigned* p, unsigned v) { return __hip_atomic_fetch_add(p, v, __ATOMIC_RELAXED, __HIP_MEMORY_SCOPE_AGENT); }
__device__ __forceinline__ unsigned xb_xcc_id() { return (unsigned)__builtin_amdgcn_s_getreg((3 << 11) | 20) & 0xFu; }
#define XB_SPIN(cond, bar) do { unsigned _sp = 0; while (cond) { __builtin_amdgcn_s_sleep(1); \
    if ((++_sp & 255u) == 0u) { if (xb_ld(&(bar)[XB_TMO])) break; if (_sp > XB_SPIN_CAP) { atomicAdd(&(bar)[XB_TMO], 1u); break; } } } } while (0)
struct XcdBarrier { unsigned* bar; unsigned x; volatile LAS unsigned* st; };
__device__ __forceinline__ XcdBarrier xcd_barrier_post(unsigned* bar, volatile LAS unsigned* st) {
    XcdBarrier b; b.bar = bar; b.x = xb_xcc_id(); b.st = st;
    if (threadIdx.x == 0) (void)xb_add(&bar[XB_XCNT(b.x)], 1u);
    return b;
}
__device__ __forceinline__ void xcd_barrier_complete(unsigned* bar, unsigned x, unsigned& nloc, unsigned& nx) {
    const unsigned G = gridDim.x * gridDim.y * gridDim.z;
    unsigned sum, cnt, mine, sp = 0u;
    for (;;) {
        sum = 0u; cnt = 0u; mine = 0u;
#pragma unroll
        for (unsigned j = 0; j < 16; ++j) { const unsigned c = xb_ld(&bar[XB_XCNT(j)]); sum += c; cnt += (c > 0u) ? 1u : 0u; mine = (j == x) ? c : mine; }
        if (sum == G) break;
        __builtin_amdgcn_s_sleep(1);
        if ((++sp & 255u) == 0u) { if (xb_ld(&bar[XB_TMO])) break; if (sp > XB_SPIN_CAP) { atomicAdd(&bar[XB_TMO], 1u); break; } }
    }
    nloc = mine > 0u ? mine : 1u; nx = cnt > 0u ? cnt : 1u;
}
__device__ __forceinline__ void xcd_barrier(const XcdBarrier& b) {
    asm volatile("s_waitcnt vmcnt(0)" ::: "memory");
    __syncthreads();
    if (threadIdx.x == 0) {
        unsigned* bar = b.bar;
        __builtin_amdgcn_s_waitcnt(0);
        unsigned nloc = b.st[0], nx = b.st[1];
        if (nloc == 0u) { xcd_barrier_complete(bar, b.x, nloc, nx); b.st[0] = nloc; b.st[1] = nx; }
        const unsigned old = xb_add(&bar[XB_XSUB(b.x)], 1u);
        const unsigned gen = old / nloc;
        if (old + 1u == (gen + 1u) * nloc) {
            __builtin_amdgcn_fence(__ATOMIC_RELEASE, "agent");
            asm volatile("s_waitcnt vmcnt(0)" ::: "memory");
            const unsigned og = xb_add(&bar[XB_TOP], 1u);
            const unsigned tg = og / nx;
            if (og + 1u == (tg + 1u) * nx) xb_add(&bar[XB_TOPGEN], 1u);
            else XB_SPIN(xb_ld(&bar[XB_TOPGEN]) == tg, bar);
            __builtin_amdgcn_fence(__ATOMIC_ACQUIRE, "agent");
            xb_add(&bar[XB_XGEN(b.x)], 1u);
            asm volatile("s_waitcnt vmcnt(0)" ::: "memory");
        } else {
            XB_SPIN(xb_ld(&bar[XB_XGEN(b.x)]) == gen, bar);
            __builtin_amdgcn_fence(__ATOMIC_ACQUIRE, "agent");
            asm volatile("s_waitcnt vmcnt(0)" ::: "memory");
        }
    }
    __syncthreads();
}
#endif

constexpr int LDS_BYTES = 163840;
constexpr int LDS_BARW = LDS_BYTES - 16;

#ifndef PH_MASK
#define PH_MASK 0xFFFFFFFFu
#endif
#ifndef PROBE_DUP
#define PROBE_DUP 0u
#endif
#define DUP_N(k) (1 + (int)((PROBE_DUP >> phase_class(k)) & 1u))
#define PH_BIT(k) ((PH_MASK >> phase_class(k)) & 1u)
#ifdef HIPEMU
static void run_phase(const Params& pp, int ph, unsigned char* lds)
#define GRID_BAR() do {} while (0)
#define IN(k) (ph == (k))
#define GLDS lds
#define LOADP() const Params& p = pp
#else
typedef const __attribute__((address_space(4))) unsigned char* kargp_t;
__device__ __forceinline__ kargp_t karg_ptr() { kargp_t kp = (kargp_t)__builtin_amdgcn_kernarg_segment_ptr(); asm volatile("" : "+s"(kp)); return kp; }
#define LOADP() Params p; __builtin_memcpy(&p, karg_ptr(), sizeof(Params))
#define IN(k) (PH_BIT(k) && ph_lo <= (k) && (k) < ph_hi)
#define GLDS ((LAS unsigned char*)lds_raw)
__global__ void __launch_bounds__(512, 2) mega_fwd(Params p_unused)
#endif
{
#ifndef HIPEMU
    extern __shared__ __attribute__((aligned(16))) unsigned char lds_raw[];
    unsigned char* lds = lds_raw;
    if (threadIdx.x == 0) { *(volatile unsigned*)(lds_raw + LDS_BARW) = 0u; *(volatile unsigned*)(lds_raw + LDS_BARW + 4) = 0u; }
    __syncthreads();
    int ph_lo, ph_hi; XcdBarrier bar;
    { LOADP(); ph_lo = p.ph_lo; ph_hi = p.ph_hi; bar.bar = p.bar; bar.x = 0; bar.st = nullptr; }
    const bool multi = (ph_hi - ph_lo) > 1;
    if (multi) bar = xcd_barrier_post(bar.bar, (volatile LAS unsigned*)(lds_raw + LDS_BARW));
#define GRID_BAR() do { if (multi) xcd_barrier(bar); } while (0)
#endif
    if (IN(0)) { for (int rep = 0; rep < DUP_N(0); ++rep) { LOADP(); phase_convert(p, lds, 0); GRID_BAR(); } }
    if (IN(1)) {
        LOADP();
        pg8::Gemm g{p.csil, p.wt_ada, 256, MODW, D}; pg8::StaticOrder S; S.init(256, MODW, gridDim.x, blockIdx.x);
        pg8::EpiAda E{p.modbuf, p.b_ada, p.b_ada_final};
        pg8::gemm_phase<pg8::EpiAda, pg8::StaticOrder>(GLDS, g, S, E);
    }
    if (IN(1)) { LOADP(); phase_convert(p, lds, 1); GRID_BAR(); }
#define LAYER(l) do { \
        constexpr int base = 2 + 12 * (l); \
        if (IN(base + 0)) { for (int rep = 0; rep < DUP_N(base + 0); ++rep) { LOADP(); phase_norm(p, (l) == 0 ? p.x_prompt : p.xb, (l) == 0 ? p.x_sample : p.xb + (size_t)NP * D, p.norm1_g + (l) * D, (l) * NMOD + 0 * D, (l) * NMOD + 1 * D, p.hA, nullptr); GRID_BAR(); } } \
        if (IN(base + 1)) { for (int rep = 0; rep < DUP_N(base + 1); ++rep) { LOADP(); \
            pg8::Gemm g{p.hA, p.wt_in + (size_t)(l) * ZW * D, MPAD, ZW, D}; pg8::StaticOrder S; S.init(MPAD, ZW, gridDim.x, blockIdx.x); \
            pg8::EpiBf16 E{p.z, ZW}; \
            pg8::gemm_phase<pg8::EpiBf16, pg8::StaticOrder>(GLDS, g, S, E); } } \
        if (IN(base + 1)) { LOADP(); phase_tbl_slot(p, (l)); GRID_BAR(); } \
        if (IN(base + 2)) { for (int rep = 0; rep < DUP_N(base + 2); ++rep) { LOADP(); phase_mix1(p, (l), lds); GRID_BAR(); } } \
        if (IN(base + 3)) { for (int rep = 0; rep < DUP_N(base + 3); ++rep) { LOADP(); phase_mix2(p, (l)); GRID_BAR(); } } \
        if (IN(base + 4)) { LOADP(); phase_mix3(p, (l), lds); } \
        if (IN(base + 4)) { LOADP(); \
            pg8::Gemm g{p.pooled, p.wt_pool + (size_t)(l) * 1024 * 256, 4 * MPAD, 1024, 256}; pg8::PoolOrder S{(int)gridDim.x, (int)(gridDim.x - 1 - blockIdx.x)}; \
            pg8::EpiPool E{p.cat, p.pool_b + (l) * PW, p.pool_scale + (l) * PW}; \
            pg8::gemm_phase<pg8::EpiPool, pg8::PoolOrder>(GLDS, g, S, E); \
            GRID_BAR(); } \
        if (IN(base + 5)) { for (int rep = 0; rep < DUP_N(base + 5); ++rep) { LOADP(); \
            pg8::Gemm g{p.cat, p.wt_out + (size_t)(l) * D * D, MBIG, D, D}; pg8::StaticOrder S; S.init(MBIG, D, gridDim.x, blockIdx.x); \
            pg8::EpiResid E{(l) == 0 ? p.x_prompt : p.xb, (l) == 0 ? p.x_sample : p.xb + (size_t)NP * D, p.modbuf + (l) * NMOD + 2 * D, p.xa}; \
            pg8::gemm_phase<pg8::EpiResid, pg8::StaticOrder>(GLDS, g, S, E); \
            { SmallResid sf{E.xlo, E.xhi, E.gmod, E.out}; small_gemm(p.cat, p.wt_out + (size_t)(l) * D * D, D, lds, sf); } \
            GRID_BAR(); } } \
        if (IN(base + 6)) { for (int rep = 0; rep < DUP_N(base + 6); ++rep) { LOADP(); phase_norm(p, p.xa, p.xa + (size_t)NP * D, p.norm2_g + (l) * D, (l) * NMOD + 3 * D, (l) * NMOD + 4 * D, p.hB, nullptr); GRID_BAR(); } } \
        if (IN(base + 7)) { for (int rep = 0; rep < DUP_N(base + 7); ++rep) { LOADP(); \
            pg8::Gemm g{p.hB, p.wt_q + (size_t)(l) * D * D, MBIG, D, D}; pg8::StaticOrder S; S.init(MBIG, D, gridDim.x, blockIdx.x); \
            pg8::EpiF32 E{p.qry, D}; \
            pg8::gemm_phase<pg8::EpiF32, pg8::StaticOrder>(GLDS, g, S, E); \
            { SmallF32 sf{p.qry}; small_gemm(p.hB, p.wt_q + (size_t)(l) * D * D, D, lds, sf); } \
            GRID_BAR(); } } \
        if (IN(base + 8)) { for (int rep = 0; rep < DUP_N(base + 8); ++rep) { LOADP(); phase_select(p, (l), lds); GRID_BAR(); } } \
        if (IN(base + 9)) { for (int rep = 0; rep < DUP_N(base + 9); ++rep) { LOADP(); phase_peer_u(p, (l), lds); GRID_BAR(); } } \
        if (IN(base + 10)) { LOADP(); phase_peer_c(p, (l)); GRID_BAR(); } \
        if (IN(base + 11)) { for (int rep = 0; rep < DUP_N(base + 11); ++rep) { LOADP(); phase_peer_v(p, (l), lds); GRID_BAR(); } } \
    } while (0)
    LAYER(0);
    LAYER(1);
    if (IN(26)) { LOADP(); phase_norm(p, p.xb, p.xb + (size_t)NP * D, p.final_g, 2 * NMOD, 2 * NMOD + D, nullptr, p.out + OFF_Y); }
#undef LAYER
#undef IN
#undef GRID_BAR
#undef GLDS
#undef LOADP
}

struct WsLayout { size_t bar, modbuf, csil, wt_ada, wt_in, wt_out, wt_q, wt_pool, u8, v8, su, sv, iscu, part, hg_oin, hg_ds, hg_gam, hg_qh, hg_sc, hA, hB, z, pooled, cat, xa, xb, qry, eidx, gate, ab16, end; };
static WsLayout ws_layout() {
    WsLayout L; size_t o = 0;
    auto take = [&](size_t bytes) { const size_t r = o; o += (bytes + 255) & ~(size_t)255; return r; };
    L.bar = take(16384);
    L.modbuf = take((size_t)256 * MODW * 4);
    L.csil = take((size_t)256 * D * 2);
    L.wt_ada = take((size_t)MODW * D * 2);
    L.wt_in = take((size_t)2 * ZW * D * 2);
    L.wt_out = take((size_t)2 * D * D * 2);
    L.wt_q = take((size_t)2 * D * D * 2);
    L.wt_pool = take((size_t)2 * 1024 * 256 * 2);
    L.u8 = take((size_t)2 * NE * D);
    L.v8 = take((size_t)2 * NE * D);
    L.su = take((size_t)2 * NE * 4);
    L.sv = take((size_t)2 * NE * 4);
    L.iscu = take((size_t)MPAD * 128 * 4);
    L.part = take((size_t)MPAD * 8 * 128 * 4);
    L.hg_oin = take((size_t)hg::NUNIT * 64 * 128 * 2);
    L.hg_ds = take((size_t)hg::NUNIT * 128 * 128 * 2);
    L.hg_gam = take((size_t)hg::NUNIT * 128 * 4);
    L.hg_qh = take((size_t)NP * 1024 * 2);
    L.hg_sc = take((size_t)hg::NUNIT * 128 * 128 * 2);
    L.hA = take((size_t)MPAD * D * 2);
    L.hB = take((size_t)MPAD * D * 2);
    L.z = take((size_t)MPAD * ZW * 2);
    L.pooled = take((size_t)4 * MPAD * 256 * 2);
    L.cat = take((size_t)MPAD * D * 2);
    L.xa = take((size_t)MPAD * D * 4);
    L.xb = take((size_t)MPAD * D * 4);
    L.qry = take((size_t)MPAD * D * 4);
    L.eidx = take((size_t)MPAD * 128 * 2);
    L.gate = take((size_t)MPAD * 128 * 4);
    L.ab16 = take((size_t)MPAD * 128 * 2);
    L.end = o;
    return L;
}
static void fill_params(Params& p, void* const* d_in, void* d_out, void* d_ws) {
    const float** f = (const float**)&p;
    for (int i = 0; i < 24; ++i) f[i] = (const float*)d_in[i];
    p.out = (float*)d_out;
    const WsLayout L = ws_layout(); unsigned char* w = (unsigned char*)d_ws;
    p.bar = (unsigned*)(w + L.bar); p.modbuf = (float*)(w + L.modbuf); p.csil = (bf16_t*)(w + L.csil); p.wt_ada = (bf16_t*)(w + L.wt_ada); p.wt_in = (bf16_t*)(w + L.wt_in);
    p.wt_out = (bf16_t*)(w + L.wt_out); p.wt_q = (bf16_t*)(w + L.wt_q); p.wt_pool = (bf16_t*)(w + L.wt_pool); p.u8 = w + L.u8; p.v8 = w + L.v8; p.su = (float*)(w + L.su); p.sv = (float*)(w + L.sv); p.iscu = (float*)(w + L.iscu); p.part = (float*)(w + L.part); p.hg_oin = (bf16_t*)(w + L.hg_oin); p.hg_ds = (bf16_t*)(w + L.hg_ds); p.hg_gam = (float*)(w + L.hg_gam); p.hg_qh = (bf16_t*)(w + L.hg_qh); p.hg_sc = (bf16_t*)(w + L.hg_sc);
    p.hA = (bf16_t*)(w + L.hA); p.hB = (bf16_t*)(w + L.hB); p.z = (bf16_t*)(w + L.z); p.pooled = (bf16_t*)(w + L.pooled); p.cat = (bf16_t*)(w + L.cat);
    p.xa = (float*)(w + L.xa); p.xb = (float*)(w + L.xb); p.qry = (float*)(w + L.qry); p.eidx = (unsigned short*)(w + L.eidx); p.gate = (float*)(w + L.gate); p.ab16 = (bf16_t*)(w + L.ab16);
}

#ifndef HIPEMU
#ifndef MK_ONE_LAUNCH
#define MK_ONE_LAUNCH 1
#endif
extern "C" void kernel_launch(void* const* d_in, const int* in_sizes, int n_in, void* d_out, int out_size, void* d_ws, size_t ws_size, hipStream_t stream) {
    static int grid = 0;
    if (grid == 0) {
        const WsLayout L = ws_layout();
        if (n_in != 24 || (size_t)out_size != OUT_TOTAL || ws_size < L.end) { fprintf(stderr, "kernel_launch: unexpected shapes (n_in %d, out %d, ws %zu < %zu)\n", n_in, out_size, ws_size, L.end); grid = -1; return; }
        int dev = 0, cus = 0, per_cu = 0;
        hipGetDevice(&dev); hipDeviceGetAttribute(&cus, hipDeviceAttributeMultiprocessorCount, dev);
        if (hipFuncSetAttribute((const void*)mega_fwd, hipFuncAttributeMaxDynamicSharedMemorySize, LDS_BYTES) != hipSuccess) { fprintf(stderr, "kernel_launch: hipFuncSetAttribute failed\n"); grid = -1; return; }
        hipOccupancyMaxActiveBlocksPerMultiprocessor(&per_cu, (const void*)mega_fwd, 512, LDS_BYTES);
        (void)hipGetLastError();
        if (per_cu < 1) fprintf(stderr, "kernel_launch: occupancy query says %d blocks per CU\n", per_cu);
        grid = cus;
    }
    if (grid < 0) return;
    Params p{};
    fill_params(p, d_in, d_out, d_ws);
    hipMemsetAsync(p.bar, 0, 16384, stream);
#if MK_ONE_LAUNCH
    p.ph_lo = 0; p.ph_hi = N_PHASES;
    hipLaunchKernelGGL(mega_fwd, dim3(grid), dim3(512), LDS_BYTES, stream, p);
#else
    for (int ph = 0; ph < N_PHASES; ++ph) { p.ph_lo = ph; p.ph_hi = ph + 1; hipLaunchKernelGGL(mega_fwd, dim3(grid), dim3(512), LDS_BYTES, stream, p); }
#endif
}
#endif
```

Before: 2.273 ms.

## Store residual streams in bf16 and quantize PEER U table to fp4

The intermediate residual buffers xa/xb change from fp32 to bf16. Every norm, residual epilogue and PEER-v writeback now reads and writes packed bf16, which halves the traffic on those buffers. The PEER U expert table moves from fp8 to fp4 with bf16 dot2 instructions and a single pass over the full 256-column slice, which drops the two-chunk LDS accumulation. Both changes lower precision and add accuracy risk in exchange for less memory bandwidth.

```diff
diff --git a/kernel.hip b/kernel.hip
--- a/kernel.hip
+++ b/kernel.hip
@@ -58,7 +58,7 @@
         *lb_logits, *hgrn_norm_g, *pool_w, *pool_b, *pool_scale, *peer_wq, *peer_keys, *peer_u, *peer_v, *final_g, *w_ada_final, *b_ada_final;
     float* out;
     unsigned* bar; float* modbuf; bf16_t* csil; bf16_t* wt_ada; bf16_t* wt_in; bf16_t* wt_out; bf16_t* wt_q; bf16_t* wt_pool;
-    unsigned char* u8; unsigned char* v8; float* su; float* sv; float* iscu; float* part; bf16_t* hg_oin; bf16_t* hg_ds; float* hg_gam; bf16_t* hg_qh; bf16_t* hg_sc; bf16_t* hA; bf16_t* hB; bf16_t* z; bf16_t* pooled; bf16_t* cat; float* xa; float* xb; float* qry; unsigned short* eidx; float* gate; bf16_t* ab16;
+    unsigned char* u8; unsigned char* v8; float* su; float* sv; float* iscu; float* part; bf16_t* hg_oin; bf16_t* hg_ds; float* hg_gam; bf16_t* hg_qh; bf16_t* hg_sc; bf16_t* hA; bf16_t* hB; bf16_t* z; bf16_t* pooled; bf16_t* cat; bf16_t* xa; bf16_t* xb; float* qry; unsigned short* eidx; float* gate; bf16_t* ab16;
     int ph_lo, ph_hi;
 };
 
@@ -149,6 +149,17 @@
 }
 #endif
 DEV void fp4x32_dec2(u32x4 q, f32x2* o) { fp4x8_dec2(q.x, o); fp4x8_dec2(q.y, o + 4); fp4x8_dec2(q.z, o + 8); fp4x8_dec2(q.w, o + 12); }
+#ifdef HIPEMU
+DEV void fp4x8_decb(unsigned w, unsigned* o) { for (int k = 0; k < 4; ++k) o[k] = f2bf(emu_fp4_dec1((w >> (8 * k)) & 15u)) | (f2bf(emu_fp4_dec1((w >> (8 * k + 4)) & 15u)) << 16); }
+DEV float dot2bf(unsigned a, unsigned b, float c) { return c + lo16(a) * lo16(b) + hi16(a) * hi16(b); }
+#else
+typedef __bf16 bf16x2v_t __attribute__((ext_vector_type(2)));
+DEV void fp4x8_decb(unsigned w, unsigned* o) {
+    o[0] = __builtin_bit_cast(unsigned, __builtin_amdgcn_cvt_scalef32_pk_bf16_fp4(w, 1.0f, 0)); o[1] = __builtin_bit_cast(unsigned, __builtin_amdgcn_cvt_scalef32_pk_bf16_fp4(w, 1.0f, 1));
+    o[2] = __builtin_bit_cast(unsigned, __builtin_amdgcn_cvt_scalef32_pk_bf16_fp4(w, 1.0f, 2)); o[3] = __builtin_bit_cast(unsigned, __builtin_amdgcn_cvt_scalef32_pk_bf16_fp4(w, 1.0f, 3));
+}
+DEV float dot2bf(unsigned a, unsigned b, float c) { return __builtin_amdgcn_fdot2_f32_bf16(__builtin_bit_cast(bf16x2v_t, a), __builtin_bit_cast(bf16x2v_t, b), c, false); }
+#endif
 
 namespace pg8 {
 constexpr int BM = 256, BK = 64, HALF = 128, HTB = HALF * BK * 2, STAGE_BYTES = 8 * HTB, NXCD = 8, WGM = 8;
@@ -214,7 +225,7 @@
 };
 struct EpiResid {
     static constexpr bool PERM = false;
-    const float* xlo; const float* xhi; const float* gmod  ; float* out;
+    const float* xlo; const float* xhi; const bf16_t* x16; const float* gmod  ; bf16_t* out;
     DEV void operator()(const f32x4 (&acc)[2][2][4][2], const Unit& u, int wr, int wc, int fr, int fq) const {
         const int row0 = u.pm * BM + wr * 64 + fr, col0 = u.pn * BM + wc * 32 + 4 * fq;
 #pragma unroll
@@ -223,14 +234,16 @@
             for (int m = 0; m < 4; ++m) {
                 const int row = row0 + ai * HALF + m * 16;
                 if (row < NTOK) {
-                    const float* xr = (row < NP ? xlo + (size_t)row * D : xhi + (size_t)(row - NP) * D) + col0;
                     const float* gr = gmod + (size_t)tok_batch(row) * MODW + col0;
-                    float* rowp = out + (size_t)row * D + col0;
+                    bf16_t* rowp = out + (size_t)row * D + col0;
 #pragma unroll
                     for (int bj = 0; bj < 2; ++bj)
 #pragma unroll
-                        for (int n = 0; n < 2; ++n) { const f32x4 xv = *(const f32x4*)(xr + bj * HALF + n * 16), gv = *(const f32x4*)(gr + bj * HALF + n * 16);
-                            *(f32x4*)(rowp + bj * HALF + n * 16) = xv + gv * acc[ai][bj][m][n]; }
+                        for (int n = 0; n < 2; ++n) { f32x4 xv;
+                            if (x16) { const u32x2 xw = *(const u32x2*)(x16 + (size_t)row * D + col0 + bj * HALF + n * 16); xv = (f32x4){lo16(xw.x), hi16(xw.x), lo16(xw.y), hi16(xw.y)}; }
+                            else xv = *(const f32x4*)((row < NP ? xlo + (size_t)row * D : xhi + (size_t)(row - NP) * D) + col0 + bj * HALF + n * 16);
+                            const f32x4 gv = *(const f32x4*)(gr + bj * HALF + n * 16), o = xv + gv * acc[ai][bj][m][n];
+                            u32x2 ow; ow.x = pack2(o[0], o[1]); ow.y = pack2(o[2], o[3]); *(u32x2*)(rowp + bj * HALF + n * 16) = ow; }
                 }
             }
     }
@@ -432,9 +445,12 @@
         __syncthreads();
     }
 }
-struct SmallResid { const float* xlo; const float* xhi; const float* gmod; float* out;
-    DEV void operator()(int row, int col, f32x4 v0, f32x4 v1) const { const float* xr = (row < NP ? xlo + (size_t)row * D : xhi + (size_t)(row - NP) * D) + col; const float* gr = gmod + (size_t)tok_batch(row) * MODW + col;
-        float* o = out + (size_t)row * D + col; *(f32x4*)o = *(const f32x4*)xr + *(const f32x4*)gr * v0; *(f32x4*)(o + 4) = *(const f32x4*)(xr + 4) + *(const f32x4*)(gr + 4) * v1; } };
+struct SmallResid { const float* xlo; const float* xhi; const bf16_t* x16; const float* gmod; bf16_t* out;
+    DEV void operator()(int row, int col, f32x4 v0, f32x4 v1) const { const float* gr = gmod + (size_t)tok_batch(row) * MODW + col; f32x4 x0, x1;
+        if (x16) { const u32x4 xw = *(const u32x4*)(x16 + (size_t)row * D + col); x0 = (f32x4){lo16(xw.x), hi16(xw.x), lo16(xw.y), hi16(xw.y)}; x1 = (f32x4){lo16(xw.z), hi16(xw.z), lo16(xw.w), hi16(xw.w)}; }
+        else { const float* xr = (row < NP ? xlo + (size_t)row * D : xhi + (size_t)(row - NP) * D) + col; x0 = *(const f32x4*)xr; x1 = *(const f32x4*)(xr + 4); }
+        const f32x4 o0 = x0 + *(const f32x4*)gr * v0, o1 = x1 + *(const f32x4*)(gr + 4) * v1;
+        u32x4 ow; ow.x = pack2(o0[0], o0[1]); ow.y = pack2(o0[2], o0[3]); ow.z = pack2(o1[0], o1[1]); ow.w = pack2(o1[2], o1[3]); *(u32x4*)(out + (size_t)row * D + col) = ow; } };
 struct SmallF32 { float* out; DEV void operator()(int row, int col, f32x4 v0, f32x4 v1) const { float* o = out + (size_t)row * D + col; *(f32x4*)o = v0; *(f32x4*)(o + 4) = v1; } };
 
 DEV void transpose_tile(const float* src, int ld_src, bf16_t* dst, int ld_dst, float* tile) {
@@ -459,19 +475,11 @@
 #pragma unroll
     for (int k = 0; k < 8; ++k) { v[k] = *(const f32x4*)(src + 4 * lane + 256 * k); am = fmaxf(am, fmaxf(fmaxf(fabsf(v[k][0]), fabsf(v[k][1])), fmaxf(fabsf(v[k][2]), fabsf(v[k][3])))); }
     am = wave_max(am);
-    if (which == 0) {
-        unsigned char* tab = p.u8 + (size_t)l * NE * D;
-        const float sc = am > 0.f ? 224.0f / am : 1.0f;
-#pragma unroll
-        for (int k = 0; k < 8; ++k) *(unsigned*)(tab + ((size_t)(2 * k + (lane >> 5)) * NE + e) * 128 + 4 * (lane & 31)) = fp8x4_enc(v[k][0] * sc, v[k][1] * sc, v[k][2] * sc, v[k][3] * sc);
-        if (lane == 0) p.su[rr] = am > 0.f ? am * (1.0f / 224.0f) : 1.0f;
-    } else {
-        unsigned char* tab = p.v8 + (size_t)l * NE * (D / 2);
-        const float sc = am > 0.f ? 6.0f / am : 1.0f;
-#pragma unroll
-        for (int k = 0; k < 8; ++k) *(unsigned short*)(tab + ((size_t)k * NE + e) * 128 + 2 * lane) = (unsigned short)fp4x4_enc(v[k][0] * sc, v[k][1] * sc, v[k][2] * sc, v[k][3] * sc);
-        if (lane == 0) p.sv[rr] = am > 0.f ? am * (1.0f / 6.0f) : 1.0f;
-    }
+    unsigned char* tab = (which ? p.v8 : p.u8) + (size_t)l * NE * (D / 2);
+    const float sc = am > 0.f ? 6.0f / am : 1.0f;
+#pragma unroll
+    for (int k = 0; k < 8; ++k) *(unsigned short*)(tab + ((size_t)k * NE + e) * 128 + 2 * lane) = (unsigned short)fp4x4_enc(v[k][0] * sc, v[k][1] * sc, v[k][2] * sc, v[k][3] * sc);
+    if (lane == 0) (which ? p.sv : p.su)[rr] = am > 0.f ? am * (1.0f / 6.0f) : 1.0f;
 }
 DEV void phase_tbl_slot(const Params& p, int l) {
     const int idle = gemm_in_idle_blocks(), first = (int)gridDim.x - idle;
@@ -522,14 +530,16 @@
     }
 }
 
-DEV void phase_norm(const Params& p, const float* xlo, const float* xhi, const float* gn, int sh_off, int sc_off, bf16_t* obf, float* of32) {
+DEV void phase_norm(const Params& p, const float* xlo, const float* xhi, const bf16_t* x16, const float* gn, int sh_off, int sc_off, bf16_t* obf, float* of32) {
     const int lane = threadIdx.x & 63, gw = blockIdx.x * 8 + wave_id(), nw = gridDim.x * 8;
     for (int t = gw; t < NTOK; t += nw) {
-        const float* xr = t < NP ? xlo + (size_t)t * D : xhi + (size_t)(t - NP) * D;
+        const float* xr = x16 ? nullptr : (t < NP ? xlo + (size_t)t * D : xhi + (size_t)(t - NP) * D);
         const float* mrow = p.modbuf + (size_t)tok_batch(t) * MODW;
         f32x4 v[8]; float ss = 0.f;
 #pragma unroll
-        for (int c = 0; c < 4; ++c) { const int col = c * 512 + lane * 8; v[2 * c] = *(const f32x4*)(xr + col); v[2 * c + 1] = *(const f32x4*)(xr + col + 4);
+        for (int c = 0; c < 4; ++c) { const int col = c * 512 + lane * 8;
+            if (x16) { const u32x4 xw = *(const u32x4*)(x16 + (size_t)t * D + col); v[2 * c] = (f32x4){lo16(xw.x), hi16(xw.x), lo16(xw.y), hi16(xw.y)}; v[2 * c + 1] = (f32x4){lo16(xw.z), hi16(xw.z), lo16(xw.w), hi16(xw.w)}; }
+            else { v[2 * c] = *(const f32x4*)(xr + col); v[2 * c + 1] = *(const f32x4*)(xr + col + 4); }
 #pragma unroll
             for (int j = 0; j < 4; ++j) ss += v[2 * c][j] * v[2 * c][j] + v[2 * c + 1][j] * v[2 * c + 1][j]; }
         ss = wave_sum(ss);
@@ -1040,53 +1050,47 @@
     d.xs_first = sl ? (int)(blockIdx.x & 7) : 0; d.xs_step = sl ? 8 : 1; d.t_begin = rank * tpr; d.t_end = d.t_begin + tpr < NTOK ? d.t_begin + tpr : NTOK;
     return d;
 }
-struct PeerTok { u32x4 e0, e1, ha, hb; };
+struct PeerTok { u32x4 e0, e1, h[4]; };
 DEV void peer_fetch_u(const Params& p, int t, int c0, int g8, PeerTok& k) {
     const u32x4* ep = (const u32x4*)(p.eidx + (size_t)t * 128 + 16 * g8); k.e0 = ep[0]; k.e1 = ep[1];
-    k.ha = *(const u32x4*)(p.hB + (size_t)t * D + c0); k.hb = *(const u32x4*)(p.hB + (size_t)t * D + c0 + 8);
+    const u32x4* hp = (const u32x4*)(p.hB + (size_t)t * D + c0);
+#pragma unroll
+    for (int i = 0; i < 4; ++i) k.h[i] = hp[i];
 }
 DEV void phase_peer_u(const Params& p, int l, unsigned char* lds) {
     const int lane = threadIdx.x & 63, w = wave_id(), j8 = lane & 7, g8 = lane >> 3;
     const bool b2 = (j8 & 4) != 0, b1 = (j8 & 2) != 0, b0 = (j8 & 1) != 0;
     const PeerDeal dl = peer_deal();
-    const unsigned char* U = p.u8 + (size_t)l * NE * D;
-    float* lp = (float*)lds;
-    for (int xs = dl.xs_first; xs < 8; xs += dl.xs_step)
-    for (int t0 = dl.t_begin; t0 < dl.t_end; t0 += PEER_TB) {
-        const int nb = dl.t_end - t0 < PEER_TB ? dl.t_end - t0 : PEER_TB;
-        for (int ch = 0; ch < 2; ++ch) {
-            const int c0 = 256 * xs + 128 * ch + 16 * j8;
-            const unsigned char* Us = U + (size_t)(2 * xs + ch) * NE * 128; const unsigned joff = 16u * (unsigned)j8;
-            PeerTok nx; if (w < nb) peer_fetch_u(p, t0 + w, c0, g8, nx);
-            for (int tk = w; tk < nb; tk += 8) {
-                const int t = t0 + tk;
-                const PeerTok cu = nx;
-                const unsigned ew[8] = {cu.e0.x, cu.e0.y, cu.e0.z, cu.e0.w, cu.e1.x, cu.e1.y, cu.e1.z, cu.e1.w}; unsigned ev[16];
-#pragma unroll
-                for (int i = 0; i < 8; ++i) { ev[2 * i] = ew[i] & 0xffffu; ev[2 * i + 1] = ew[i] >> 16; }
-                u32x4 q[16];
-#pragma unroll
-                for (int i = 0; i < 16; ++i) q[i] = *(const u32x4*)(Us + (ev[i] * 128u + joff));
-                if (tk + 8 < nb) peer_fetch_u(p, t + 8, c0, g8, nx);
-                const u32x4 ha = cu.ha, hb = cu.hb;
-                const f32x2 hf[8] = {{lo16(ha.x), hi16(ha.x)}, {lo16(ha.y), hi16(ha.y)}, {lo16(ha.z), hi16(ha.z)}, {lo16(ha.w), hi16(ha.w)}, {lo16(hb.x), hi16(hb.x)}, {lo16(hb.y), hi16(hb.y)}, {lo16(hb.z), hi16(hb.z)}, {lo16(hb.w), hi16(hb.w)}};
-                float ps[16];
-#pragma unroll
-                for (int i = 0; i < 16; ++i) { f32x2 dq[8]; fp8x16_dec2(q[i], dq); f32x2 a = dq[0] * hf[0];
-#pragma unroll
-                    for (int k = 1; k < 8; ++k) a = __builtin_elementwise_fma(dq[k], hf[k], a);
-                    ps[i] = a[0] + a[1]; }
-                float q8[8], q4[4], q2[2];
-#pragma unroll
-                for (int k = 0; k < 8; ++k) { const float keep = b2 ? ps[8 + k] : ps[k], send = b2 ? ps[k] : ps[8 + k]; q8[k] = keep + DPP_HMIRROR(send); }
-#pragma unroll
-                for (int k = 0; k < 4; ++k) { const float keep = b1 ? q8[4 + k] : q8[k], send = b1 ? q8[k] : q8[4 + k]; q4[k] = keep + DPP_XOR2(send); }
-#pragma unroll
-                for (int k = 0; k < 2; ++k) { const float keep = b0 ? q4[2 + k] : q4[k], send = b0 ? q4[k] : q4[2 + k]; q2[k] = keep + DPP_XOR1(send); }
-                float* lrow = lp + tk * 128 + 16 * g8 + 2 * j8;
-                if (ch == 0) { lrow[0] = q2[0]; lrow[1] = q2[1]; }
-                else { float* dst = p.part + ((size_t)t * 8 + xs) * 128 + 16 * g8 + 2 * j8; *(f32x2*)dst = (f32x2){q2[0] + lrow[0], q2[1] + lrow[1]}; }
-            }
+    const unsigned char* U = p.u8 + (size_t)l * NE * (D / 2);
+    for (int xs = dl.xs_first; xs < 8; xs += dl.xs_step) {
+        const int c0 = 256 * xs + 32 * j8;
+        const unsigned char* Us = U + (size_t)xs * NE * 128; const unsigned joff = 16u * (unsigned)j8;
+        PeerTok nx; if (dl.t_begin + w < dl.t_end) peer_fetch_u(p, dl.t_begin + w, c0, g8, nx);
+        for (int t = dl.t_begin + w; t < dl.t_end; t += 8) {
+            const PeerTok cu = nx;
+            const unsigned ew[8] = {cu.e0.x, cu.e0.y, cu.e0.z, cu.e0.w, cu.e1.x, cu.e1.y, cu.e1.z, cu.e1.w}; unsigned ev[16];
+#pragma unroll
+            for (int i = 0; i < 8; ++i) { ev[2 * i] = ew[i] & 0xffffu; ev[2 * i + 1] = ew[i] >> 16; }
+            u32x4 q[16];
+#pragma unroll
+            for (int i = 0; i < 16; ++i) q[i] = *(const u32x4*)(Us + (ev[i] * 128u + joff));
+            if (t + 8 < dl.t_end) peer_fetch_u(p, t + 8, c0, g8, nx);
+            const unsigned hw[16] = {cu.h[0].x, cu.h[0].y, cu.h[0].z, cu.h[0].w, cu.h[1].x, cu.h[1].y, cu.h[1].z, cu.h[1].w, cu.h[2].x, cu.h[2].y, cu.h[2].z, cu.h[2].w, cu.h[3].x, cu.h[3].y, cu.h[3].z, cu.h[3].w};
+            float ps[16];
+#pragma unroll
+            for (int i = 0; i < 16; ++i) { unsigned dq[16]; fp4x8_decb(q[i].x, dq); fp4x8_decb(q[i].y, dq + 4); fp4x8_decb(q[i].z, dq + 8); fp4x8_decb(q[i].w, dq + 12);
+                float a = 0.f, b = 0.f;
+#pragma unroll
+                for (int k = 0; k < 8; ++k) { a = dot2bf(dq[2 * k], hw[2 * k], a); b = dot2bf(dq[2 * k + 1], hw[2 * k + 1], b); }
+                ps[i] = a + b; }
+            float q8[8], q4[4], q2[2];
+#pragma unroll
+            for (int k = 0; k < 8; ++k) { const float keep = b2 ? ps[8 + k] : ps[k], send = b2 ? ps[k] : ps[8 + k]; q8[k] = keep + DPP_HMIRROR(send); }
+#pragma unroll
+            for (int k = 0; k < 4; ++k) { const float keep = b1 ? q8[4 + k] : q8[k], send = b1 ? q8[k] : q8[4 + k]; q4[k] = keep + DPP_XOR2(send); }
+#pragma unroll
+            for (int k = 0; k < 2; ++k) { const float keep = b0 ? q4[2 + k] : q4[k], send = b0 ? q4[k] : q4[2 + k]; q2[k] = keep + DPP_XOR1(send); }
+            float* dst = p.part + ((size_t)t * 8 + xs) * 128 + 16 * g8 + 2 * j8; *(f32x2*)dst = (f32x2){q2[0], q2[1]};
         }
     }
 }
@@ -1100,11 +1104,11 @@
         p.ab16[i] = (bf16_t)f2bf(gelu_erf(sacc * su) * gt * sv);
     }
 }
-struct PeerTokV { u32x4 e0, e1, a0, a1; f32x4 x1, g2; };
+struct PeerTokV { u32x4 e0, e1, a0, a1; u32x2 x1; f32x4 g2; };
 DEV void peer_fetch_v(const Params& p, int l, int t, int col, int g8, PeerTokV& k) {
     const u32x4* ep = (const u32x4*)(p.eidx + (size_t)t * 128 + 16 * g8); k.e0 = ep[0]; k.e1 = ep[1];
     const u32x4* ap = (const u32x4*)(p.ab16 + (size_t)t * 128 + 16 * g8); k.a0 = ap[0]; k.a1 = ap[1];
-    k.x1 = *(const f32x4*)(p.xa + (size_t)t * D + col); k.g2 = *(const f32x4*)(p.modbuf + (size_t)tok_batch(t) * MODW + l * NMOD + 5 * D + col);
+    k.x1 = *(const u32x2*)(p.xa + (size_t)t * D + col); k.g2 = *(const f32x4*)(p.modbuf + (size_t)tok_batch(t) * MODW + l * NMOD + 5 * D + col);
 }
 DEV void phase_peer_v(const Params& p, int l, unsigned char* lds) {
     const int lane = threadIdx.x & 63, w = wave_id(), j8 = lane & 7, g8 = lane >> 3;
@@ -1144,10 +1148,10 @@
             for (int k = 0; k < 8; ++k) q8[k] = xsum16(q16[k], q16[8 + k]);
 #pragma unroll
             for (int k = 0; k < 4; ++k) q4[k] = xsum32(q8[k], q8[4 + k]);
-            f32x4 o;
-#pragma unroll
-            for (int k = 0; k < 4; ++k) o[k] = cu.x1[k] + cu.g2[k] * q4[k];
-            *(f32x4*)(p.xb + (size_t)t * D + col) = o;
+            const f32x4 x1v = (f32x4){lo16(cu.x1.x), hi16(cu.x1.x), lo16(cu.x1.y), hi16(cu.x1.y)}; f32x4 o;
+#pragma unroll
+            for (int k = 0; k < 4; ++k) o[k] = x1v[k] + cu.g2[k] * q4[k];
+            u32x2 ow; ow.x = pack2(o[0], o[1]); ow.y = pack2(o[2], o[3]); *(u32x2*)(p.xb + (size_t)t * D + col) = ow;
         }
     }
 }
@@ -1264,7 +1268,7 @@
     if (IN(1)) { LOADP(); phase_convert(p, lds, 1); GRID_BAR(); }
 #define LAYER(l) do { \
         constexpr int base = 2 + 12 * (l); \
-        if (IN(base + 0)) { for (int rep = 0; rep < DUP_N(base + 0); ++rep) { LOADP(); phase_norm(p, (l) == 0 ? p.x_prompt : p.xb, (l) == 0 ? p.x_sample : p.xb + (size_t)NP * D, p.norm1_g + (l) * D, (l) * NMOD + 0 * D, (l) * NMOD + 1 * D, p.hA, nullptr); GRID_BAR(); } } \
+        if (IN(base + 0)) { for (int rep = 0; rep < DUP_N(base + 0); ++rep) { LOADP(); phase_norm(p, p.x_prompt, p.x_sample, (l) == 0 ? (const bf16_t*)nullptr : p.xb, p.norm1_g + (l) * D, (l) * NMOD + 0 * D, (l) * NMOD + 1 * D, p.hA, nullptr); GRID_BAR(); } } \
         if (IN(base + 1)) { for (int rep = 0; rep < DUP_N(base + 1); ++rep) { LOADP(); \
             pg8::Gemm g{p.hA, p.wt_in + (size_t)(l) * ZW * D, MPAD, ZW, D}; pg8::StaticOrder S; S.init(MPAD, ZW, gridDim.x, blockIdx.x); \
             pg8::EpiBf16 E{p.z, ZW}; \
@@ -1280,11 +1284,11 @@
             GRID_BAR(); } \
         if (IN(base + 5)) { for (int rep = 0; rep < DUP_N(base + 5); ++rep) { LOADP(); \
             pg8::Gemm g{p.cat, p.wt_out + (size_t)(l) * D * D, MBIG, D, D}; pg8::StaticOrder S; S.init(MBIG, D, gridDim.x, blockIdx.x); \
-            pg8::EpiResid E{(l) == 0 ? p.x_prompt : p.xb, (l) == 0 ? p.x_sample : p.xb + (size_t)NP * D, p.modbuf + (l) * NMOD + 2 * D, p.xa}; \
+            pg8::EpiResid E{p.x_prompt, p.x_sample, (l) == 0 ? (const bf16_t*)nullptr : p.xb, p.modbuf + (l) * NMOD + 2 * D, p.xa}; \
             pg8::gemm_phase<pg8::EpiResid, pg8::StaticOrder>(GLDS, g, S, E); \
-            { SmallResid sf{E.xlo, E.xhi, E.gmod, E.out}; small_gemm(p.cat, p.wt_out + (size_t)(l) * D * D, D, lds, sf); } \
+            { SmallResid sf{E.xlo, E.xhi, E.x16, E.gmod, E.out}; small_gemm(p.cat, p.wt_out + (size_t)(l) * D * D, D, lds, sf); } \
             GRID_BAR(); } } \
-        if (IN(base + 6)) { for (int rep = 0; rep < DUP_N(base + 6); ++rep) { LOADP(); phase_norm(p, p.xa, p.xa + (size_t)NP * D, p.norm2_g + (l) * D, (l) * NMOD + 3 * D, (l) * NMOD + 4 * D, p.hB, nullptr); GRID_BAR(); } } \
+        if (IN(base + 6)) { for (int rep = 0; rep < DUP_N(base + 6); ++rep) { LOADP(); phase_norm(p, nullptr, nullptr, p.xa, p.norm2_g + (l) * D, (l) * NMOD + 3 * D, (l) * NMOD + 4 * D, p.hB, nullptr); GRID_BAR(); } } \
         if (IN(base + 7)) { for (int rep = 0; rep < DUP_N(base + 7); ++rep) { LOADP(); \
             pg8::Gemm g{p.hB, p.wt_q + (size_t)(l) * D * D, MBIG, D, D}; pg8::StaticOrder S; S.init(MBIG, D, gridDim.x, blockIdx.x); \
             pg8::EpiF32 E{p.qry, D}; \
@@ -1298,7 +1302,7 @@
     } while (0)
     LAYER(0);
     LAYER(1);
-    if (IN(26)) { LOADP(); phase_norm(p, p.xb, p.xb + (size_t)NP * D, p.final_g, 2 * NMOD, 2 * NMOD + D, nullptr, p.out + OFF_Y); }
+    if (IN(26)) { LOADP(); phase_norm(p, nullptr, nullptr, p.xb, p.final_g, 2 * NMOD, 2 * NMOD + D, nullptr, p.out + OFF_Y); }
 #undef LAYER
 #undef IN
 #undef GRID_BAR
@@ -1334,8 +1338,8 @@
     L.z = take((size_t)MPAD * ZW * 2);
     L.pooled = take((size_t)4 * MPAD * 256 * 2);
     L.cat = take((size_t)MPAD * D * 2);
-    L.xa = take((size_t)MPAD * D * 4);
-    L.xb = take((size_t)MPAD * D * 4);
+    L.xa = take((size_t)MPAD * D * 2);
+    L.xb = take((size_t)MPAD * D * 2);
     L.qry = take((size_t)MPAD * D * 4);
     L.eidx = take((size_t)MPAD * 128 * 2);
     L.gate = take((size_t)MPAD * 128 * 4);
@@ -1351,7 +1355,7 @@
     p.bar = (unsigned*)(w + L.bar); p.modbuf = (float*)(w + L.modbuf); p.csil = (bf16_t*)(w + L.csil); p.wt_ada = (bf16_t*)(w + L.wt_ada); p.wt_in = (bf16_t*)(w + L.wt_in);
     p.wt_out = (bf16_t*)(w + L.wt_out); p.wt_q = (bf16_t*)(w + L.wt_q); p.wt_pool = (bf16_t*)(w + L.wt_pool); p.u8 = w + L.u8; p.v8 = w + L.v8; p.su = (float*)(w + L.su); p.sv = (float*)(w + L.sv); p.iscu = (float*)(w + L.iscu); p.part = (float*)(w + L.part); p.hg_oin = (bf16_t*)(w + L.hg_oin); p.hg_ds = (bf16_t*)(w + L.hg_ds); p.hg_gam = (float*)(w + L.hg_gam); p.hg_qh = (bf16_t*)(w + L.hg_qh); p.hg_sc = (bf16_t*)(w + L.hg_sc);
     p.hA = (bf16_t*)(w + L.hA); p.hB = (bf16_t*)(w + L.hB); p.z = (bf16_t*)(w + L.z); p.pooled = (bf16_t*)(w + L.pooled); p.cat = (bf16_t*)(w + L.cat);
-    p.xa = (float*)(w + L.xa); p.xb = (float*)(w + L.xb); p.qry = (float*)(w + L.qry); p.eidx = (unsigned short*)(w + L.eidx); p.gate = (float*)(w + L.gate); p.ab16 = (bf16_t*)(w + L.ab16);
+    p.xa = (bf16_t*)(w + L.xa); p.xb = (bf16_t*)(w + L.xb); p.qry = (float*)(w + L.qry); p.eidx = (unsigned short*)(w + L.eidx); p.gate = (float*)(w + L.gate); p.ab16 = (bf16_t*)(w + L.ab16);
 }
 
 #ifndef HIPEMU
```

Measured after the change: 2.170 ms. 4.5% less time.
